# Performance work log

Measured on AMD Instinct MI355X. Metric: run time of the kernel, lower is better.

The kernel has to match this reference:

```python
"""Hybrid diffusion-backbone trunk over latent tokens with a context prefix.

Each layer is one post-normalised (DeepNorm) mixer sub-layer with adaLN modulation:
  u = x*(1+scale)+shift; one combined input projection feeds three parallel branches
  (A) grouped-query softmax attention with per-head RMS-normed q/k and 2-D axial rotary,
  (B) bidirectional multi-scale retention (chunkwise recurrent form),
  (C) bidirectional Mamba-2 SSD (grouped heads, centred depthwise conv on x/B/C, gated RMSNorm).
  Each branch has its own SiLU gate path, is projected to D_MODEL, merged by per-channel sigmoid
  gates computed from u, then passed through one output projection;
  x <- LayerNorm(alpha*x + gate*y).
Context tokens share all layer weights, are modulated by c_ctx, and read only context tokens;
latent tokens read all latent and all context tokens (recurrent scans start from the final context state).

Inputs: x (BATCH, SEQ, D_MODEL), c (BATCH, D_MODEL), ctx (BATCH, CTX_LEN, D_MODEL), c_ctx (D_MODEL,),
plus per-layer parameters stacked on a leading DEPTH axis.
Output: latent stream (BATCH, SEQ, D_MODEL).
"""
import jax, jax.numpy as jnp
from jax import lax
import numpy as np

D_MODEL = 2048
BATCH = 2
SEQ = 8192
DEPTH = 4

GRID_W = 64
CTX_LEN = 256

HEAD_DIM = 128
ATTN_HEADS = 8
ATTN_KV_HEADS = 2
ATTN_WIDTH = ATTN_HEADS * HEAD_DIM
ATTN_KV_WIDTH = ATTN_KV_HEADS * HEAD_DIM
Q_BLOCK = 128
ROPE_BASE = 10000.0

RET_HEADS = 4
RET_QK_DIM = 128
RET_V_DIM = 256
RET_QK_WIDTH = RET_HEADS * RET_QK_DIM
RET_V_WIDTH = RET_HEADS * RET_V_DIM

SSM_INNER = 1024
SSM_HEAD_DIM = 64
SSM_HEADS = SSM_INNER // SSM_HEAD_DIM
SSM_GROUPS = 2
SSM_HPG = SSM_HEADS // SSM_GROUPS
SSM_STATE = 128
SSM_CONV = 5
SSM_CONV_CH = SSM_INNER + 2 * SSM_GROUPS * SSM_STATE

CHUNK = 128
BRANCH_WIDTH = 1024
N_BRANCHES = 3

IN_SPLITS = (ATTN_WIDTH, ATTN_KV_WIDTH, ATTN_KV_WIDTH, ATTN_WIDTH,
             RET_QK_WIDTH, RET_QK_WIDTH, RET_V_WIDTH, RET_V_WIDTH,
             SSM_INNER, SSM_GROUPS * SSM_STATE, SSM_GROUPS * SSM_STATE,
             2 * SSM_HEADS, SSM_INNER,
             N_BRANCHES * D_MODEL)
IN_WIDTH = sum(IN_SPLITS)
IN_INDICES = [int(i) for i in np.cumsum(IN_SPLITS)[:-1]]

DEEPNORM_ALPHA = (2 * DEPTH) ** 0.25
DEEPNORM_BETA = (8 * DEPTH) ** -0.25
NORM_EPS = 1e-6


def _standardize(x):
    xf = x.astype(jnp.float32)
    mu = jnp.mean(xf, -1, keepdims=True)
    var = jnp.mean(jnp.square(xf - mu), -1, keepdims=True)
    return ((xf - mu) * lax.rsqrt(var + NORM_EPS)).astype(x.dtype)


def _layer_norm(x, g, b):
    return _standardize(x) * g + b


def _rms_normalize(x):
    xf = x.astype(jnp.float32)
    return (xf * lax.rsqrt(jnp.mean(xf * xf, -1, keepdims=True) + NORM_EPS)).astype(x.dtype)


def _axial_rope_tables(rows, dtype):
    row = jnp.repeat(jnp.arange(rows, dtype=jnp.float32), GRID_W)
    col = jnp.tile(jnp.arange(GRID_W, dtype=jnp.float32), rows)
    n_freq = HEAD_DIM // 4
    inv = ROPE_BASE ** (-jnp.arange(n_freq, dtype=jnp.float32) / n_freq)
    ang_r = row[:, None] * inv
    ang_c = col[:, None] * inv
    ang = jnp.concatenate([ang_r, ang_r, ang_c, ang_c], -1)
    return jnp.cos(ang).astype(dtype), jnp.sin(ang).astype(dtype)


def _apply_axial_rope(x, cos, sin):
    half = x.shape[-1] // 2
    quarter = half // 2
    def rot(z):
        return jnp.concatenate([-z[..., quarter:], z[..., :quarter]], -1)
    xrot = jnp.concatenate([rot(x[..., :half]), rot(x[..., half:])], -1)
    return x * cos[:, None, :] + xrot * sin[:, None, :]


def _dwconv(u, w, b):
    pad = (SSM_CONV - 1) // 2
    out = lax.conv_general_dilated(u, w[:, None, :], window_strides=(1,), padding=[(pad, pad)],
                                   dimension_numbers=('NWC', 'WIO', 'NWC'),
                                   feature_group_count=u.shape[-1])
    return out + b


def _attend_blocks(q, keys, vals):
    B, Lq, Hq, Dh = q.shape
    G = Hq // ATTN_KV_HEADS
    qb = q.reshape(B, Lq // Q_BLOCK, Q_BLOCK, ATTN_KV_HEADS, G, Dh).transpose(1, 0, 3, 4, 2, 5)
    scale = Dh ** -0.5
    def block(qblk):
        s = jnp.einsum('bhgqd,bkhd->bhgqk', qblk, keys).astype(jnp.float32) * scale
        p = jax.nn.softmax(s, axis=-1).astype(vals.dtype)
        return jnp.einsum('bhgqk,bkhd->bhgqd', p, vals)
    o = lax.map(block, qb)
    return o.transpose(1, 0, 4, 2, 3, 5).reshape(B, Lq, Hq * Dh)


def _chunked_scan(q, k, v, log_a, s0):
    '''Chunked linear recurrence h_t = exp(a_t) h_{t-1} + k_t^T v_t, y_t = q_t h_t.
    q, k (B, L, G, N); v (B, L, G, Hg, P); log_a (B, L, G, Hg) float32; s0 (B, G, Hg, N, P).'''
    B, L, G, N = q.shape
    nc = L // CHUNK
    def chunks(t):
        return jnp.moveaxis(t.reshape(B, nc, CHUNK, *t.shape[2:]), 1, 0)
    lower = jnp.tril(jnp.ones((CHUNK, CHUNK), dtype=bool))
    def body(state, inp):
        qc, kc, vc, ac = inp
        acum = jnp.cumsum(ac, axis=1)
        at = jnp.moveaxis(acum, 1, -1)
        diff = at[..., :, None] - at[..., None, :]
        decay = jnp.exp(jnp.where(lower, diff, -jnp.inf)).astype(vc.dtype)
        scores = jnp.einsum('bign,bjgn->bgij', qc, kc)
        y = jnp.einsum('bghij,bjghp->bighp', scores[:, :, None] * decay, vc)
        y = y + jnp.einsum('bign,bghnp->bighp', qc, state) * jnp.exp(acum)[..., None].astype(vc.dtype)
        last = acum[:, -1]
        w = jnp.exp(last[:, None] - acum).astype(vc.dtype)
        new = state * jnp.exp(last)[..., None, None].astype(state.dtype) \
            + jnp.einsum('bjgn,bjgh,bjghp->bghnp', kc, w, vc)
        return new, y
    s_final, ys = lax.scan(body, s0, (chunks(q), chunks(k), chunks(v), chunks(log_a)))
    y = jnp.moveaxis(ys, 0, 1).reshape(B, L, *v.shape[2:])
    return y, s_final


def _two_way(q, k, v_f, v_b, la_f, la_b, s0_f, s0_b):
    y_f, s_f = _chunked_scan(q, k, v_f, la_f, s0_f)
    fl = lambda t: jnp.flip(t, axis=1)
    y_b, s_b = _chunked_scan(fl(q), fl(k), fl(v_b), fl(la_b), s0_b)
    return y_f + fl(y_b), s_f, s_b


def _prepare(u, w_in, q_norm_w, k_norm_w, conv_w, conv_b, rope):
    B, L, _ = u.shape
    (aq, ak, av, ag, rq, rk, rv, rg, sx, sb, sc, sdt, sz, mg) = jnp.split(u @ w_in, IN_INDICES, axis=-1)
    aq = _rms_normalize(aq.reshape(B, L, ATTN_HEADS, HEAD_DIM)) * q_norm_w
    ak = _rms_normalize(ak.reshape(B, L, ATTN_KV_HEADS, HEAD_DIM)) * k_norm_w
    av = av.reshape(B, L, ATTN_KV_HEADS, HEAD_DIM)
    rq = rq.reshape(B, L, RET_HEADS, RET_QK_DIM)
    rk = rk.reshape(B, L, RET_HEADS, RET_QK_DIM) * (RET_QK_DIM ** -0.5)
    if rope is not None:
        cos, sin = rope
        aq, ak, rq, rk = (_apply_axial_rope(t, cos, sin) for t in (aq, ak, rq, rk))
    rv = rv.reshape(B, L, RET_HEADS, 1, RET_V_DIM)
    xbc = jax.nn.silu(_dwconv(jnp.concatenate([sx, sb, sc], -1), conv_w, conv_b))
    sx, sb, sc = jnp.split(xbc, [SSM_INNER, SSM_INNER + SSM_GROUPS * SSM_STATE], axis=-1)
    return {'aq': aq, 'ak': ak, 'av': av, 'ag': ag, 'rq': rq, 'rk': rk, 'rv': rv, 'rg': rg,
            'sx': sx, 'sb': sb, 'sc': sc, 'sdt': sdt, 'sz': sz, 'mg': mg}


def _retention(t, log_decay, s0_f, s0_b):
    B, L = t['rq'].shape[:2]
    la_f, la_b = (jnp.broadcast_to(log_decay[d].astype(jnp.float32)[:, None], (B, L, RET_HEADS, 1))
                  for d in range(2))
    return _two_way(t['rq'], t['rk'], t['rv'], t['rv'], la_f, la_b, s0_f, s0_b)


def _ssd(t, dt_bias, a_log, d_skip, s0_f, s0_b):
    B, L = t['sx'].shape[:2]
    x = t['sx'].reshape(B, L, SSM_GROUPS, SSM_HPG, SSM_HEAD_DIM)
    bm = t['sb'].reshape(B, L, SSM_GROUPS, SSM_STATE)
    cm = t['sc'].reshape(B, L, SSM_GROUPS, SSM_STATE)
    dt = jax.nn.softplus(t['sdt'].astype(jnp.float32).reshape(B, L, 2, SSM_HEADS)
                         + dt_bias.astype(jnp.float32))
    la = (dt * -jnp.exp(a_log.astype(jnp.float32))).reshape(B, L, 2, SSM_GROUPS, SSM_HPG)
    dt = dt.reshape(B, L, 2, SSM_GROUPS, SSM_HPG).astype(x.dtype)
    v_f = x * dt[:, :, 0, :, :, None]
    v_b = x * dt[:, :, 1, :, :, None]
    y, s_f, s_b = _two_way(cm, bm, v_f, v_b, la[:, :, 0], la[:, :, 1], s0_f, s0_b)
    y = y + d_skip.reshape(SSM_GROUPS, SSM_HPG, 1) * x
    return y, s_f, s_b


def _merge(t, attn, ret, ssm, ret_gn_w, ssm_norm_w, w_branch, w_out):
    B, L = attn.shape[:2]
    a = attn * jax.nn.silu(t['ag'])
    r = _standardize(ret.reshape(B, L, RET_HEADS, RET_V_DIM)).reshape(B, L, RET_V_WIDTH) \
        * ret_gn_w * jax.nn.silu(t['rg'])
    s = ssm.reshape(B, L, SSM_INNER) * jax.nn.silu(t['sz'])
    s = _rms_normalize(s.reshape(B, L, SSM_GROUPS, SSM_INNER // SSM_GROUPS)).reshape(B, L, SSM_INNER) * ssm_norm_w
    gates = jax.nn.sigmoid(t['mg'].reshape(B, L, N_BRANCHES, D_MODEL))
    merged = gates[:, :, 0] * (a @ w_branch[0]) + gates[:, :, 1] * (r @ w_branch[1]) \
        + gates[:, :, 2] * (s @ w_branch[2])
    return merged @ w_out


def _layer(x, xc, c, c_ctx, rope, ada_w, ada_b, w_in, q_norm_w, k_norm_w, ret_log_decay, ret_gn_w,
           conv_w, conv_b, dt_bias, a_log, d_skip, ssm_norm_w, w_branch, w_out, ln_g, ln_b, update_ctx):
    B = x.shape[0]
    shift, scale, gate = jnp.split(jax.nn.silu(c) @ ada_w + ada_b, 3, axis=-1)
    shift_c, scale_c, gate_c = jnp.split(jax.nn.silu(c_ctx) @ ada_w + ada_b, 3, axis=-1)
    u = x * (1 + scale[:, None]) + shift[:, None]
    uc = xc * (1 + scale_c) + shift_c
    t = _prepare(u, w_in, q_norm_w, k_norm_w, conv_w, conv_b, rope)
    tc = _prepare(uc, w_in, q_norm_w, k_norm_w, conv_w, conv_b, None)

    zr = jnp.zeros((B, RET_HEADS, 1, RET_QK_DIM, RET_V_DIM), x.dtype)
    zs = jnp.zeros((B, SSM_GROUPS, SSM_HPG, SSM_STATE, SSM_HEAD_DIM), x.dtype)
    ret_c, ret_sf, ret_sb = _retention(tc, ret_log_decay, zr, zr)
    ssm_c, ssm_sf, ssm_sb = _ssd(tc, dt_bias, a_log, d_skip, zs, zs)

    attn = _attend_blocks(t['aq'], jnp.concatenate([t['ak'], tc['ak']], axis=1),
                          jnp.concatenate([t['av'], tc['av']], axis=1))
    ret, _, _ = _retention(t, ret_log_decay, ret_sf, ret_sb)
    ssm, _, _ = _ssd(t, dt_bias, a_log, d_skip, ssm_sf, ssm_sb)
    y = _merge(t, attn, ret, ssm, ret_gn_w, ssm_norm_w, w_branch, w_out)
    x_new = _layer_norm(DEEPNORM_ALPHA * x + gate[:, None] * y, ln_g, ln_b)

    if update_ctx:
        attn_c = _attend_blocks(tc['aq'], tc['ak'], tc['av'])
        yc = _merge(tc, attn_c, ret_c, ssm_c, ret_gn_w, ssm_norm_w, w_branch, w_out)
        xc = _layer_norm(DEEPNORM_ALPHA * xc + gate_c * yc, ln_g, ln_b)
    return x_new, xc


def setup_inputs(seed: int = 0) -> dict:
    key = jax.random.key(seed)
    ks = jax.random.split(key, 24)
    f32 = jnp.float32
    def nrm(k, shape, s):
        return s * jax.random.normal(k, shape, f32)
    x = nrm(ks[0], (BATCH, SEQ, D_MODEL), 1.0)
    c = nrm(ks[1], (BATCH, D_MODEL), 1.0)
    ctx = nrm(ks[2], (BATCH, CTX_LEN, D_MODEL), 1.0)
    c_ctx = nrm(ks[3], (D_MODEL,), 1.0)
    ada_w = nrm(ks[4], (DEPTH, D_MODEL, 3 * D_MODEL), D_MODEL ** -0.5)
    ada_b = nrm(ks[5], (DEPTH, 3 * D_MODEL), 0.02)
    w_in = nrm(ks[6], (DEPTH, D_MODEL, IN_WIDTH), D_MODEL ** -0.5)
    attn_q_norm = 1.0 + nrm(ks[7], (DEPTH, HEAD_DIM), 0.02)
    attn_k_norm = 1.0 + nrm(ks[8], (DEPTH, HEAD_DIM), 0.02)
    base = jnp.log1p(-(2.0 ** (-5.0 - jnp.arange(RET_HEADS, dtype=f32))))
    ret_log_decay = base * (1.0 + nrm(ks[9], (DEPTH, 2, RET_HEADS), 0.05))
    ret_gn_w = 1.0 + nrm(ks[10], (DEPTH, RET_V_WIDTH), 0.02)
    ssm_conv_w = nrm(ks[11], (DEPTH, SSM_CONV, SSM_CONV_CH), SSM_CONV ** -0.5)
    ssm_conv_b = nrm(ks[12], (DEPTH, SSM_CONV_CH), 0.02)
    dt0 = jnp.exp(jax.random.uniform(ks[13], (DEPTH, 2, SSM_HEADS), f32, np.log(1e-3), np.log(1e-1)))
    ssm_dt_bias = dt0 + jnp.log(-jnp.expm1(-dt0))
    ssm_a_log = jnp.log(jax.random.uniform(ks[14], (DEPTH, 2, SSM_HEADS), f32, 1.0, 16.0))
    ssm_d = 1.0 + nrm(ks[15], (DEPTH, SSM_HEADS), 0.1)
    ssm_norm_w = 1.0 + nrm(ks[16], (DEPTH, SSM_INNER), 0.02)
    w_branch = nrm(ks[17], (DEPTH, N_BRANCHES, BRANCH_WIDTH, D_MODEL), DEEPNORM_BETA * BRANCH_WIDTH ** -0.5)
    w_out = nrm(ks[18], (DEPTH, D_MODEL, D_MODEL), DEEPNORM_BETA * D_MODEL ** -0.5)
    ln_g = 1.0 + nrm(ks[19], (DEPTH, D_MODEL), 0.02)
    ln_b = nrm(ks[20], (DEPTH, D_MODEL), 0.02)
    return {'x': x, 'c': c, 'ctx': ctx, 'c_ctx': c_ctx, 'ada_w': ada_w, 'ada_b': ada_b, 'w_in': w_in,
            'attn_q_norm': attn_q_norm, 'attn_k_norm': attn_k_norm, 'ret_log_decay': ret_log_decay,
            'ret_gn_w': ret_gn_w, 'ssm_conv_w': ssm_conv_w, 'ssm_conv_b': ssm_conv_b,
            'ssm_dt_bias': ssm_dt_bias, 'ssm_a_log': ssm_a_log, 'ssm_d': ssm_d, 'ssm_norm_w': ssm_norm_w,
            'w_branch': w_branch, 'w_out': w_out, 'ln_g': ln_g, 'ln_b': ln_b}


def reference(x, c, ctx, c_ctx, ada_w, ada_b, w_in, attn_q_norm, attn_k_norm, ret_log_decay, ret_gn_w,
              ssm_conv_w, ssm_conv_b, ssm_dt_bias, ssm_a_log, ssm_d, ssm_norm_w, w_branch, w_out,
              ln_g, ln_b):
    rows = x.shape[1] // GRID_W
    rope = _axial_rope_tables(rows, x.dtype)
    xc = ctx
    for l in range(DEPTH):
        x, xc = _layer(x, xc, c, c_ctx, rope, ada_w[l], ada_b[l], w_in[l], attn_q_norm[l], attn_k_norm[l],
                       ret_log_decay[l], ret_gn_w[l], ssm_conv_w[l], ssm_conv_b[l], ssm_dt_bias[l],
                       ssm_a_log[l], ssm_d[l], ssm_norm_w[l], w_branch[l], w_out[l], ln_g[l], ln_b[l],
                       l < DEPTH - 1)
    return x
```

## Files before the change

kernel.hip:

```cpp
#include <hip/hip_runtime.h>
#include <hip/hip_bf16.h>
#include <hip/hip_cooperative_groups.h>
#include <cstdio>
#include <cstdint>
namespace cg = cooperative_groups;

typedef unsigned short bf16_t;
typedef short bf16x8 __attribute__((ext_vector_type(8)));
typedef short s16x4 __attribute__((ext_vector_type(4)));
typedef float f32x4 __attribute__((ext_vector_type(4)));
typedef unsigned u32x4 __attribute__((ext_vector_type(4)));
typedef unsigned u32x2 __attribute__((ext_vector_type(2)));

constexpr int NBATCH = 2, LSEQ = 8192, CTXL = 256, LT = LSEQ + CTXL  , MROWS = NBATCH * LT  , DM = 2048, DEPTH = 4;
constexpr int INW = 14368, NTC = 14592  ;
constexpr int C_AQ = 0, C_AK = 1024, C_AV = 1280, C_AG = 1536, C_RQ = 2560, C_RK = 3072, C_RV = 3584, C_RG = 4608, C_SX = 5632, C_SZ = 7168, C_MG = 8192, C_DT = 14336;
constexpr int XBCW = 1536, NCH = 66  ;
constexpr float NEPS = 1e-6f, DN_ALPHA = 1.6817928305074290f  ;
#ifndef REP_INPROJ
#define REP_INPROJ 1
#endif
#ifndef REP_ATTN
#define REP_ATTN 1
#endif
#ifndef REP_SOUT
#define REP_SOUT 1
#endif
#ifndef REP_AONLY
#define REP_AONLY 1
#endif
#ifndef REP_G23
#define REP_G23 1
#endif
#ifndef REP_SYNC
#define REP_SYNC 0
#endif
#ifndef REP_LN
#define REP_LN 1
#endif
constexpr int LDS_BYTES = 152 * 1024 + 256;

constexpr size_t al256(size_t x) { return (x + 255) / 256 * 256; }
constexpr size_t SZ_WIN = (size_t)NTC * DM * 2, SZ_WBR = (size_t)3 * DM * 1024 * 2, SZ_WOUT = (size_t)DM * DM * 2;
constexpr size_t WS_WIN = 0;
constexpr size_t WS_WBR = WS_WIN + DEPTH * SZ_WIN;
constexpr size_t WS_WOUT = WS_WBR + DEPTH * SZ_WBR;
constexpr size_t WS_T = WS_WOUT + DEPTH * SZ_WOUT;
constexpr size_t WS_XBC = WS_T + (size_t)MROWS * NTC * 2;
constexpr size_t WS_U = WS_XBC + (size_t)MROWS * XBCW * 2;
constexpr size_t WS_XR = WS_U + (size_t)MROWS * DM * 2;
constexpr size_t WS_BR = WS_XR + (size_t)MROWS * DM * 4;
constexpr size_t WS_MG = WS_BR + (size_t)3 * MROWS * 1024 * 2;
constexpr size_t WS_KC = WS_MG + (size_t)MROWS * DM * 2;
constexpr size_t WS_VC = WS_KC + (size_t)NBATCH * 2 * LT * 128 * 2;
constexpr size_t WS_ST = WS_VC + (size_t)NBATCH * 2 * LT * 128 * 2;
constexpr size_t WS_DT = WS_ST + (size_t)NBATCH * NCH * 32 * 2 * 8192 * 2;
constexpr size_t WS_CT = WS_DT + (size_t)MROWS * 32 * 4;
constexpr size_t WS_ADAP = al256(WS_CT + (size_t)NBATCH * NCH * 32 * 2 * 4);
constexpr size_t WS_MOD = WS_ADAP + (size_t)16 * DEPTH * 3 * 6144 * 4;
constexpr size_t WS_ROPE = WS_MOD + (size_t)DEPTH * 3 * 6144 * 4;
constexpr size_t WS_SSQ = WS_ROPE + (size_t)128 * 32 * 2 * 4;
constexpr size_t WS_BAR = al256(WS_SSQ + (size_t)MROWS * 4 * 4);
constexpr size_t WS_END = WS_BAR + 16384;

struct Params {
    const float *x, *c, *ctx, *c_ctx, *ada_w, *ada_b, *w_in, *qn, *kn, *rld, *rgn, *cw, *cb, *dtb, *alog, *dsk, *snw, *wbr, *wout, *lng, *lnb;
    float* out; unsigned char* ws;
};

__device__ __forceinline__ float bf2f(bf16_t v) { return __uint_as_float(((unsigned)v) << 16); }
__device__ __forceinline__ float bflo(unsigned w) { return __uint_as_float(w << 16); }
__device__ __forceinline__ float bfhi(unsigned w) { return __uint_as_float(w & 0xffff0000u); }
__device__ __forceinline__ unsigned cvt_pk(float lo, float hi) { unsigned r; asm volatile("v_cvt_pk_bf16_f32 %0, %1, %2" : "=v"(r) : "v"(lo), "v"(hi)); return r; }
__device__ __forceinline__ bf16_t f2bf(float f) { return (bf16_t)(cvt_pk(f, 0.f) & 0xffffu); }
__device__ __forceinline__ float rcp_f(float x) { return __builtin_amdgcn_rcpf(x); }
__device__ __forceinline__ float silu_f(float x) { return x * rcp_f(1.f + __expf(-x)); }
__device__ __forceinline__ bf16x8 pack8(const float* v) { u32x4 w = {cvt_pk(v[0], v[1]), cvt_pk(v[2], v[3]), cvt_pk(v[4], v[5]), cvt_pk(v[6], v[7])}; return *reinterpret_cast<bf16x8*>(&w); }
__device__ __forceinline__ void unpack8(bf16x8 x, float* v) { u32x4 w = *reinterpret_cast<u32x4*>(&x);
    v[0] = bflo(w.x); v[1] = bfhi(w.x); v[2] = bflo(w.y); v[3] = bfhi(w.y); v[4] = bflo(w.z); v[5] = bfhi(w.z); v[6] = bflo(w.w); v[7] = bfhi(w.w); }
__device__ __forceinline__ float wave_sum(float v) {
#pragma unroll
    for (int o = 32; o >= 1; o >>= 1) v += __shfl_xor(v, o);
    return v; }
__device__ __forceinline__ int tid_() { int t = threadIdx.x; asm volatile("" : "+v"(t)); return t; }

namespace pg8 {
#define PG8_LAS __attribute__((address_space(3)))
constexpr int BM = 256, BK = 64, HALF = 128, HTB = HALF * BK * 2  , STAGE_BYTES = 8 * HTB;
__device__ __forceinline__ int lds_byte(int r, int c) { const int st = (r >> 4) * 2 + (c >> 5), rr = r & 15, cc = c & 31, ob = rr * 64 + cc * 2; return st * 1024 + (ob ^ (((ob >> 9) & 1) << 5)); }
__device__ __forceinline__ void stage_rc(int b, int& R, int& C) { const int st = b / 1024, sb = b % 1024, swz = sb ^ (((sb >> 9) & 1) << 5); R = (st >> 1) * 16 + swz / 64; C = (st & 1) * 32 + (swz % 64) / 2; }
__device__ __forceinline__ int perm32(int rho) { const int n = rho >> 4, i = rho & 15; return 8 * (i >> 2) + 4 * n + (i & 3); }
struct Unit { int pm, pn, seg; };
struct Gemm { const bf16_t* A; const bf16_t* Bt; int K, ld; size_t segA, segB, half; };

struct StaticOrder {
    int nM, nN, nwg, G, c;
    __device__ void init(int nM_, int nN_, int G_, int c_) { nM = nM_; nN = nN_; nwg = nM * nN; G = G_; c = c_; }
    __device__ bool next(int i, Unit& u) const {
        const long L = (long)i * G + c; if (L >= nwg) return false;
        int wgid = (int)L; { const int q = nwg / 8, r = nwg % 8, xcd = wgid % 8, off = wgid / 8; wgid = (xcd < r ? xcd * (q + 1) : r * (q + 1) + (xcd - r) * q) + off; }
        const int nig = 8 * nN, gid = wgid / nig, fm = gid * 8, gsz = (nM - fm) < 8 ? (nM - fm) : 8;
        u.pm = fm + ((wgid % nig) % gsz); u.pn = (wgid % nig) / gsz; u.seg = 0; return true;
    }
};
struct TileSegOrder {
    int ntiles, nseg, G, c, skipctx;
    __device__ void init(int nMt, int nseg_, int G_, int c_, int skipctx_) { ntiles = nMt * 8; nseg = nseg_; G = G_; c = c_; skipctx = skipctx_; }
    __device__ bool next(int i, Unit& u) const {
        const int ir = i / nseg; int pm, pn;
        if (G == 256) { const int x = c & 7, j = c >> 3; pm = ir * 32 + x * 4 + (j >> 3); pn = j & 7; if (pm * 8 >= ntiles) return false; }
        else { const long t = (long)ir * G + c; if (t >= ntiles) return false; pm = (int)t / 8; pn = (int)t % 8; }
        if (skipctx && pm >= 32) pm += 1;
        u.pm = pm; u.pn = pn; u.seg = i % nseg; return true;
    }
};

struct EpiT {
    static constexpr bool PERM = true;
    bf16_t* O;
    __device__ __forceinline__ bool operator()(f32x4 (&acc)[2][2][4][2], const Unit& u, int wr, int wc, int fr, int fq) const {
        const int row0 = u.pm * BM + wr * 64 + fr, col0 = u.pn * BM + wc * 32 + 8 * fq;
        const bool isgate = (u.pn >= C_MG / 256) && (u.pn < C_DT / 256);
#pragma unroll
        for (int ai = 0; ai < 2; ++ai)
#pragma unroll
            for (int m = 0; m < 4; ++m) { bf16_t* rowp = O + (size_t)(row0 + ai * HALF + m * 16) * NTC + col0;
#pragma unroll
                for (int bj = 0; bj < 2; ++bj) { f32x4 v0 = acc[ai][bj][m][0], v1 = acc[ai][bj][m][1];
                    if (isgate) {
#pragma unroll
                        for (int e = 0; e < 4; ++e) { v0[e] = rcp_f(1.f + __expf(-v0[e])); v1[e] = rcp_f(1.f + __expf(-v1[e])); } }
                    u32x4 w; w.x = cvt_pk(v0[0], v0[1]); w.y = cvt_pk(v0[2], v0[3]); w.z = cvt_pk(v1[0], v1[1]); w.w = cvt_pk(v1[2], v1[3]);
                    *(u32x4*)(rowp + bj * HALF) = w; } }
        return true;
    }
};
struct EpiGate {
    static constexpr bool PERM = true;
    const bf16_t* T; bf16_t* O; const float* SSQ;
    __device__ __forceinline__ bool operator()(f32x4 (&acc)[2][2][4][2], const Unit& u, int wr, int wc, int fr, int fq) const {
        const int seg = u.seg;
        if (seg == 0 || seg == 2) return false;
        const int row0 = u.pm * BM + wr * 64 + fr, col0 = u.pn * BM + wc * 32 + 8 * fq;
#pragma unroll
        for (int ai = 0; ai < 2; ++ai)
#pragma unroll
            for (int m = 0; m < 4; ++m) { const int row = row0 + ai * HALF + m * 16; const bf16_t* gp = T + (size_t)row * NTC + C_MG + col0;
                const f32x4 sq = *(const f32x4*)(SSQ + (size_t)row * 4);
                const float rho0 = rsqrtf((sq[0] + sq[1]) * (1.f / 512.f) + NEPS), rho1 = rsqrtf((sq[2] + sq[3]) * (1.f / 512.f) + NEPS);
#pragma unroll
                for (int bj = 0; bj < 2; ++bj) {
                    float f[8];
                    if (seg == 1) { float x[8], y[8]; unpack8(*(const bf16x8*)(gp + bj * HALF), x); unpack8(*(const bf16x8*)(gp + DM + bj * HALF), y);
#pragma unroll
                        for (int e = 0; e < 8; ++e) f[e] = x[e] * rcp_f(y[e]);
                    } else if (seg == 3) { float x[8], y[8]; unpack8(*(const bf16x8*)(gp + DM + bj * HALF), x); unpack8(*(const bf16x8*)(gp + 2 * DM + bj * HALF), y);
#pragma unroll
                        for (int e = 0; e < 8; ++e) f[e] = x[e] * rcp_f(y[e] * rho0);
                    } else if (seg == 4) { const float q = rho0 * rcp_f(rho1);
#pragma unroll
                        for (int e = 0; e < 8; ++e) f[e] = q;
                    } else { float x[8]; unpack8(*(const bf16x8*)(gp + 2 * DM + bj * HALF), x);
#pragma unroll
                        for (int e = 0; e < 8; ++e) f[e] = rho1 * x[e];
                    }
                    f32x4 v0 = acc[ai][bj][m][0], v1 = acc[ai][bj][m][1];
#pragma unroll
                    for (int e = 0; e < 4; ++e) { v0[e] *= f[e]; v1[e] *= f[4 + e]; }
                    acc[ai][bj][m][0] = v0; acc[ai][bj][m][1] = v1;
                    if (seg == 5) { u32x4 w; w.x = cvt_pk(v0[0], v0[1]); w.y = cvt_pk(v0[2], v0[3]); w.z = cvt_pk(v1[0], v1[1]); w.w = cvt_pk(v1[2], v1[3]);
                        *(u32x4*)(O + (size_t)row * DM + col0 + bj * HALF) = w; }
                } }
        return seg == 5;
    }
};
struct EpiOut {
    static constexpr bool PERM = false;
    const float* XR; const float* gate; float* V;
    __device__ __forceinline__ bool operator()(f32x4 (&acc)[2][2][4][2], const Unit& u, int wr, int wc, int fr, int fq) const {
        const int row0 = u.pm * BM + wr * 64 + fr, col0 = u.pn * BM + wc * 32 + 4 * fq;
        const int set = (u.pm % 33 == 32) ? 2 : u.pm / 33;
        const float* gp = gate + set * 6144 + col0;
        f32x4 gv[2][2];
#pragma unroll
        for (int bj = 0; bj < 2; ++bj)
#pragma unroll
            for (int n = 0; n < 2; ++n) gv[bj][n] = *(const f32x4*)(gp + bj * HALF + n * 16);
#pragma unroll
        for (int ai = 0; ai < 2; ++ai)
#pragma unroll
            for (int m = 0; m < 4; ++m) { const size_t ro = (size_t)(row0 + ai * HALF + m * 16) * DM + col0;
#pragma unroll
                for (int bj = 0; bj < 2; ++bj)
#pragma unroll
                    for (int n = 0; n < 2; ++n) { const f32x4 xv = *(const f32x4*)(XR + ro + bj * HALF + n * 16);
                        *(f32x4*)(V + ro + bj * HALF + n * 16) = xv * DN_ALPHA + gv[bj][n] * acc[ai][bj][m][n]; } }
        return true;
    }
};

template <class Epi, class Sched>
__device__ __forceinline__ void gemm_phase(PG8_LAS unsigned char* lds, const Gemm g, const Sched& S, const Epi& E) {
    const int tid = tid_(), wid = __builtin_amdgcn_readfirstlane(tid >> 6), lane = tid & 63, wr = wid >> 2, wc = wid & 3, fr = lane & 15, fq = lane >> 4;
    const int K = g.K, nt = K / BK;
    unsigned voffA[2], voffB[2];
#pragma unroll
    for (int i = 0; i < 2; ++i) { int R, C; stage_rc(tid * 16 + i * 8192, R, C); const int Rb = Epi::PERM ? ((R & ~31) + perm32(R & 31)) : R;
        voffA[i] = (unsigned)(R * g.ld + C) * 2u; voffB[i] = (unsigned)(Rb * g.ld + C) * 2u; }
    const size_t kstep = (size_t)(BK * 2);
    const size_t hstep = (size_t)HALF * g.ld * 2;
    const size_t tstep = 2 * hstep;
    const unsigned ldsw = (unsigned)wid * 1024u;
    const int aoff = lds_byte(wr * 64 + fr, fq * 8), boff = lds_byte(wc * 32 + fr, fq * 8);
#define PG8_SA(b, h) (((b) * 2 + (h)) * HTB)
#define PG8_SB(b, h) ((4 + (b) * 2 + (h)) * HTB)
#define PG8_STAGE(bufoff, gbase, voff) do { _Pragma("unroll") for (int _i = 0; _i < 2; ++_i) \
        __builtin_amdgcn_global_load_lds((const unsigned*)((const char*)(gbase) + (voff)[_i]), (PG8_LAS unsigned*)(lds + (bufoff) + ldsw + _i * 8192), 16, 0, 0); } while (0)
#define PG8_LDA(dst, b, h) do { _Pragma("unroll") for (int m = 0; m < 4; ++m) _Pragma("unroll") for (int k = 0; k < 2; ++k) dst[m][k] = *(const PG8_LAS bf16x8*)(lds + PG8_SA(b, h) + aoff + m * 2048 + k * 1024); } while (0)
#define PG8_LDB(dst, b, h) do { _Pragma("unroll") for (int n = 0; n < 2; ++n) _Pragma("unroll") for (int k = 0; k < 2; ++k) dst[n][k] = *(const PG8_LAS bf16x8*)(lds + PG8_SB(b, h) + boff + n * 2048 + k * 1024); } while (0)
#define PG8_MMA(ai, bj, At, Bt) do { __builtin_amdgcn_s_setprio(1); _Pragma("unroll") for (int m = 0; m < 4; ++m) _Pragma("unroll") for (int n = 0; n < 2; ++n) _Pragma("unroll") for (int k = 0; k < 2; ++k) \
        acc[ai][bj][m][n] = __builtin_amdgcn_mfma_f32_16x16x32_bf16(Bt[n][k], At[m][k], acc[ai][bj][m][n], 0, 0, 0); __builtin_amdgcn_s_setprio(0); } while (0)
#define PG8_WAIT_V(n) asm volatile("s_waitcnt vmcnt(" #n ")" ::: "memory")
#define PG8_WAIT_L(n) asm volatile("s_waitcnt lgkmcnt(" #n ")" ::: "memory")
#define PG8_BAR __builtin_amdgcn_s_barrier()
#define PG8_SCHED __builtin_amdgcn_sched_barrier(0)
    Unit cur, nxt; int ui = 0;
    if (!S.next(0, cur)) return;
    f32x4 acc[2][2][4][2];
#pragma unroll
    for (int a = 0; a < 2; ++a)
#pragma unroll
        for (int b = 0; b < 2; ++b)
#pragma unroll
            for (int m = 0; m < 4; ++m)
#pragma unroll
                for (int n = 0; n < 2; ++n) acc[a][b][m][n] = (f32x4){0.f, 0.f, 0.f, 0.f};
    bf16x8 At[4][2], B0[2][2], B1[2][2];
    const char* cA = (const char*)g.A + (size_t)cur.pm * tstep + (size_t)(cur.seg >> 1) * g.segA + (size_t)(cur.seg & 1) * g.half; const char* cB = (const char*)g.Bt + (size_t)cur.pn * tstep + (size_t)(cur.seg >> 1) * g.segB + (size_t)(cur.seg & 1) * g.half;
    PG8_STAGE(PG8_SB(0, 0), cB, voffB); PG8_STAGE(PG8_SA(0, 0), cA, voffA); PG8_STAGE(PG8_SB(0, 1), cB + hstep, voffB); PG8_STAGE(PG8_SA(0, 1), cA + hstep, voffA);
    if (wr == 1) PG8_BAR;
    PG8_WAIT_V(4); PG8_BAR;
    PG8_STAGE(PG8_SB(1, 0), cB + kstep, voffB); PG8_STAGE(PG8_SA(1, 0), cA + kstep, voffA); PG8_STAGE(PG8_SB(1, 1), cB + hstep + kstep, voffB);
    PG8_WAIT_V(6); PG8_BAR;
    for (;;) {
        const bool has_next = S.next(ui + 1, nxt);
        const char* nA = has_next ? (const char*)g.A + (size_t)nxt.pm * tstep + (size_t)(nxt.seg >> 1) * g.segA + (size_t)(nxt.seg & 1) * g.half : cA; const char* nB = has_next ? (const char*)g.Bt + (size_t)nxt.pn * tstep + (size_t)(nxt.seg >> 1) * g.segB + (size_t)(nxt.seg & 1) * g.half : cB;
        for (int t = 0; t < nt; t += 2) {
            const bool last = (t == nt - 2);
            const char* a1 = cA + (size_t)(t + 1) * kstep;
            const char* a2 = last ? nA : cA + (size_t)(t + 2) * kstep; const char* b2 = last ? nB : cB + (size_t)(t + 2) * kstep;
            const char* a3 = a2 + kstep; const char* b3 = b2 + kstep;

            PG8_LDB(B0, 0, 0); PG8_SCHED; PG8_LDA(At, 0, 0); PG8_STAGE(PG8_SA(1, 1), a1 + hstep, voffA);
            PG8_WAIT_L(8); PG8_BAR; PG8_WAIT_L(0); PG8_MMA(0, 0, At, B0); PG8_BAR; PG8_SCHED;
            PG8_LDB(B1, 0, 1); PG8_STAGE(PG8_SB(0, 0), b2, voffB);
            PG8_BAR; PG8_WAIT_L(0); PG8_MMA(0, 1, At, B1); PG8_BAR;
            PG8_LDA(At, 0, 1); PG8_STAGE(PG8_SA(0, 0), a2, voffA);
            PG8_BAR; PG8_WAIT_L(0); PG8_MMA(1, 0, At, B0); PG8_BAR; PG8_SCHED;
            PG8_STAGE(PG8_SB(0, 1), b2 + hstep, voffB);
            PG8_WAIT_V(6); PG8_BAR; PG8_MMA(1, 1, At, B1); PG8_BAR;
            PG8_LDB(B0, 1, 0); PG8_SCHED; PG8_LDA(At, 1, 0); PG8_STAGE(PG8_SA(0, 1), a2 + hstep, voffA);
            PG8_WAIT_L(8); PG8_BAR; PG8_WAIT_L(0); PG8_MMA(0, 0, At, B0); PG8_BAR; PG8_SCHED;
            PG8_LDB(B1, 1, 1); PG8_STAGE(PG8_SB(1, 0), b3, voffB);
            PG8_BAR; PG8_WAIT_L(0); PG8_MMA(0, 1, At, B1); PG8_BAR;
            PG8_LDA(At, 1, 1); PG8_STAGE(PG8_SA(1, 0), a3, voffA);
            PG8_BAR; PG8_WAIT_L(0); PG8_MMA(1, 0, At, B0); PG8_BAR; PG8_SCHED;
            PG8_STAGE(PG8_SB(1, 1), b3 + hstep, voffB);
            PG8_WAIT_V(6); PG8_BAR; PG8_MMA(1, 1, At, B1); PG8_BAR;
        }
        const bool rst = E(acc, cur, wr, wc, fr, fq);
        if (!has_next) break;
        if (rst) {
#pragma unroll
        for (int a = 0; a < 2; ++a)
#pragma unroll
            for (int b = 0; b < 2; ++b)
#pragma unroll
                for (int m = 0; m < 4; ++m)
#pragma unroll
                    for (int n = 0; n < 2; ++n) acc[a][b][m][n] = (f32x4){0.f, 0.f, 0.f, 0.f};
        }
        cur = nxt; cA = nA; cB = nB; ++ui;
    }
    PG8_WAIT_V(0);
    if (wr == 0) PG8_BAR;
    PG8_BAR;
#undef PG8_SA
#undef PG8_SB
#undef PG8_STAGE
#undef PG8_LDA
#undef PG8_LDB
#undef PG8_MMA
#undef PG8_WAIT_V
#undef PG8_WAIT_L
#undef PG8_BAR
#undef PG8_SCHED
}
}

namespace att {
using bf16 = __hip_bfloat16;
constexpr int D = 128, NW = 8, QBLK = 32, KVBLK = 64;
constexpr float SCALE = 0.088388347648318440f;
constexpr float THR = 8.f;
constexpr int SDEPTH = 2;
constexpr int LDQ = NTC, LDK = 128, LDO = 1024;
constexpr size_t SHM_V = KVBLK * D * 2, SHM_K = KVBLK * D * 2, SHM_ATTN = 2 * SHM_V + 2 * SHM_K + NW * 64 * 4;
using bf16x8 = __attribute__((ext_vector_type(8))) short;
using s16x4  = __attribute__((ext_vector_type(4))) short;
using f32x16 = __attribute__((ext_vector_type(16))) float;
using f32x8  = __attribute__((ext_vector_type(8))) float;
using u32x4  = __attribute__((ext_vector_type(4))) unsigned;
#define KSWZ(row, colB) ((row) * 256 + ((colB) ^ (((row) & 7) << 4)))
#define SBAR() __builtin_amdgcn_sched_barrier(0)
__device__ __forceinline__ int crow(int r, int hi) { return (r & 3) + 8 * (r >> 2) + 4 * hi; }
__device__ __forceinline__ unsigned cvtpk(float lo, float hi) {
  unsigned r; asm volatile("v_cvt_pk_bf16_f32 %0, %1, %2" : "=v"(r) : "v"(lo), "v"(hi)); return r;
}
template <typename TIn> struct Stage;
template <> struct Stage<bf16>  { using T = bf16x8;
  __device__ static __forceinline__ T ld8(const bf16* p) { return *reinterpret_cast<const bf16x8*>(p); }
  __device__ static __forceinline__ bf16x8 tobf(T x) { return x; } };
template <> struct Stage<float> { using T = f32x8;
  __device__ static __forceinline__ T ld8(const float* p) { return *reinterpret_cast<const f32x8*>(p); }
  __device__ static __forceinline__ bf16x8 tobf(T x) {
    u32x4 w = {cvtpk(x[0], x[1]), cvtpk(x[2], x[3]), cvtpk(x[4], x[5]), cvtpk(x[6], x[7])}; return *reinterpret_cast<bf16x8*>(&w); } };

__device__ __forceinline__ void partialSM(f32x16& p0, f32x16& p1, float& m_reg, float& mn, float& alpha) {
  constexpr float C = SCALE * 1.4426950408889634f;
  float pmax = p0[0]; for (int r = 1; r < 16; ++r) pmax = fmaxf(pmax, p0[r]); for (int r = 0; r < 16; ++r) pmax = fmaxf(pmax, p1[r]);
  { auto rr = __builtin_amdgcn_permlane32_swap(__float_as_uint(pmax), __float_as_uint(pmax), false, false);
    pmax = fmaxf(__uint_as_float(rr[0]), __uint_as_float(rr[1])); }
  if (__builtin_expect(__all(pmax - m_reg <= THR / SCALE), 1)) { mn = m_reg; alpha = 1.f; }
  else { mn = fmaxf(m_reg, pmax); alpha = __builtin_amdgcn_exp2f((m_reg - mn) * C); m_reg = mn; }
  float mnC = -mn * C;
  for (int r = 0; r < 16; ++r) p0[r] = fmaf(p0[r], C, mnC); for (int r = 0; r < 16; ++r) p1[r] = fmaf(p1[r], C, mnC);
  for (int r = 0; r < 16; ++r) p0[r] = __builtin_amdgcn_exp2f(p0[r]);
}
__device__ __forceinline__ void finishSM(f32x16& p0, f32x16& p1, float alpha, float& l_reg, bf16x8& pa0, bf16x8& pa1, bf16x8& pa2, bf16x8& pa3) {
  for (int r = 0; r < 16; ++r) p1[r] = __builtin_amdgcn_exp2f(p1[r]);
  float ps = 0; for (int r = 0; r < 16; ++r) ps += p0[r]; for (int r = 0; r < 16; ++r) ps += p1[r];
  { auto rr = __builtin_amdgcn_permlane32_swap(__float_as_uint(ps), __float_as_uint(ps), false, false);
    ps = __uint_as_float(rr[0]) + __uint_as_float(rr[1]); }
  l_reg = l_reg * alpha + ps;
#define PK4(P, BASE, OUT) do { unsigned a0 = cvtpk(P[BASE + 0], P[BASE + 1]), a1 = cvtpk(P[BASE + 2], P[BASE + 3]);   \
    unsigned b0 = cvtpk(P[BASE + 4], P[BASE + 5]), b1 = cvtpk(P[BASE + 6], P[BASE + 7]);                              \
    auto r0 = __builtin_amdgcn_permlane32_swap(a0, b0, false, false); auto r1 = __builtin_amdgcn_permlane32_swap(a1, b1, false, false); \
    u32x4 w = {r0[0], r1[0], r0[1], r1[1]}; OUT = *reinterpret_cast<bf16x8*>(&w); } while (0)
  PK4(p0, 0, pa0); PK4(p0, 8, pa1); PK4(p1, 0, pa2); PK4(p1, 8, pa3);
#undef PK4
}
__device__ __forceinline__ void qkt(f32x16& p0, f32x16& p1, const bf16* Ks, const bf16x8* qr, int r32, int hi) {
  p0 = f32x16{}; p1 = f32x16{};
  for (int d0 = 0; d0 < 8; ++d0) { int cb = (d0 * 16 + hi * 8) * 2;
    bf16x8 b0 = *reinterpret_cast<const bf16x8*>((const char*)Ks + KSWZ(r32, cb));
    bf16x8 b1 = *reinterpret_cast<const bf16x8*>((const char*)Ks + KSWZ(32 + r32, cb));
    p0 = __builtin_amdgcn_mfma_f32_32x32x16_bf16(b0, qr[d0], p0, 0, 0, 0);
    p1 = __builtin_amdgcn_mfma_f32_32x32x16_bf16(b1, qr[d0], p1, 0, 0, 0); }
}
__device__ __forceinline__ int v_st(int k, int c) { const int kk = (k & ~0xC) | ((k & 4) << 1) | ((k & 8) >> 1); return ((kk >> 3) * 4 + (c >> 5)) * 512 + ((kk & 7) * 32 + (c & 31)) * 2; }
__device__ __forceinline__ int v_rd_base(int lane) { return ((lane & 3) << 3) | (((lane >> 2) & 3) << 6) | (((lane >> 4) & 1) << 5) | (((lane >> 5) & 1) << 8); }
constexpr int v_rd_off(int d0, int ks, int half) { return d0 * 512 + ks * 4096 + half * 2048; }
template <int OFF> __device__ __forceinline__ s16x4 tr_read(int vb) {
  s16x4 r; asm volatile("ds_read_b64_tr_b16 %0, %1 offset:%2" : "=&v"(r) : "v"(vb), "i"(OFF) : "memory"); return r;
}
template <int D0> __device__ __forceinline__ void pv_one(f32x16& od, int vb, bf16x8 pa0, bf16x8 pa1, bf16x8 pa2, bf16x8 pa3) {
  const s16x4 l0 = tr_read<v_rd_off(D0, 0, 0)>(vb), h0 = tr_read<v_rd_off(D0, 0, 1)>(vb), l1 = tr_read<v_rd_off(D0, 1, 0)>(vb), h1 = tr_read<v_rd_off(D0, 1, 1)>(vb);
  const s16x4 l2 = tr_read<v_rd_off(D0, 2, 0)>(vb), h2 = tr_read<v_rd_off(D0, 2, 1)>(vb), l3 = tr_read<v_rd_off(D0, 3, 0)>(vb), h3 = tr_read<v_rd_off(D0, 3, 1)>(vb);
  asm volatile("s_waitcnt lgkmcnt(0)" ::: "memory"); SBAR();
#define PK(L, H) (bf16x8){L[0], L[1], L[2], L[3], H[0], H[1], H[2], H[3]}
  od = __builtin_amdgcn_mfma_f32_32x32x16_bf16(pa0, PK(l0, h0), od, 0, 0, 0);
  od = __builtin_amdgcn_mfma_f32_32x32x16_bf16(pa1, PK(l1, h1), od, 0, 0, 0);
  od = __builtin_amdgcn_mfma_f32_32x32x16_bf16(pa2, PK(l2, h2), od, 0, 0, 0);
  od = __builtin_amdgcn_mfma_f32_32x32x16_bf16(pa3, PK(l3, h3), od, 0, 0, 0);
#undef PK
}
__device__ __forceinline__ void pv_d0(f32x16* o, int vb, bf16x8 pa0, bf16x8 pa1, bf16x8 pa2, bf16x8 pa3) {
  pv_one<0>(o[0], vb, pa0, pa1, pa2, pa3); pv_one<1>(o[1], vb, pa0, pa1, pa2, pa3); pv_one<2>(o[2], vb, pa0, pa1, pa2, pa3); pv_one<3>(o[3], vb, pa0, pa1, pa2, pa3);
}

template <typename TQ>
__device__ __forceinline__ void attn_dense_body(const TQ* __restrict__ Qb, const bf16* __restrict__ Kh, const bf16* __restrict__ Vh,
                                                unsigned short* __restrict__ Ob, const unsigned short* __restrict__ Gb, int seq, char* lds) {
  using St = Stage<bf16>; using SQ = Stage<TQ>;
  const int tid = tid_(), wid = __builtin_amdgcn_readfirstlane(tid >> 6), lane = tid & 63, r32 = lane & 31, hi = lane >> 5;
  bf16* V_lds = (bf16*)lds; bf16* K_lds = (bf16*)(lds + 2 * SHM_V);
  float* ws = (float*)(lds + 2 * SHM_V + 2 * SHM_K) + wid * 64; float* li_l = ws; float* al_l = ws + 32;
  float m_reg = -1e30f, l_reg = 0; f32x16 o[4] = {}; bf16x8 qr[8];
  const TQ* Qw = Qb + (long)(wid * QBLK + r32) * LDQ + hi * 8;
#pragma unroll
  for (int d0 = 0; d0 < 8; ++d0) qr[d0] = SQ::tobf(SQ::ld8(Qw + d0 * 16));
  const int sr = tid >> 4, sc = (tid & 15) * 8, vst0 = v_st(sr, sc), vst1 = v_st(32 + sr, sc);
  const int vb0 = (int)(uintptr_t)V_lds + v_rd_base(lane);
  struct { typename St::T vs0, vs1, ks0, ks1; } sr_[SDEPTH];
#define SLOAD(i, k0) do { sr_[i].vs0 = St::ld8(&Vh[(long)((k0) + sr) * LDK + sc]); sr_[i].vs1 = St::ld8(&Vh[(long)((k0) + 32 + sr) * LDK + sc]); \
    sr_[i].ks0 = St::ld8(&Kh[(long)((k0) + sr) * LDK + sc]); sr_[i].ks1 = St::ld8(&Kh[(long)((k0) + 32 + sr) * LDK + sc]); } while (0)
#define SWRITE(b, i) do { *(bf16x8*)((char*)V_lds + (b) * SHM_V + vst0) = St::tobf(sr_[i].vs0);          \
    *(bf16x8*)((char*)V_lds + (b) * SHM_V + vst1) = St::tobf(sr_[i].vs1); int kc = sc * 2;               \
    *(bf16x8*)((char*)K_lds + (b) * SHM_K + KSWZ(sr, kc)) = St::tobf(sr_[i].ks0);                       \
    *(bf16x8*)((char*)K_lds + (b) * SHM_K + KSWZ(32 + sr, kc)) = St::tobf(sr_[i].ks1); } while (0)
#define SWAIT() do { if constexpr (SDEPTH == 2) asm volatile("s_waitcnt vmcnt(4)" ::: "memory"); else asm volatile("s_waitcnt vmcnt(0)" ::: "memory"); } while (0)
#define RESC(a) do { if (__any((a) < 1.f)) { if (hi == 0) al_l[r32] = (a); asm volatile("s_waitcnt lgkmcnt(0)" ::: "memory"); \
    for (int d = 0; d < 4; ++d) for (int r = 0; r < 16; ++r) o[d][r] *= al_l[crow(r, hi)]; } } while (0)
  f32x16 pA0, pA1, pB0, pB1; float mnA, mnB, alA, alB; bf16x8 pa0, pa1, pa2, pa3; const int NT = seq / KVBLK;
  constexpr int SE = 0, SO = SDEPTH - 1;
  SLOAD(SE, 0); asm volatile("s_waitcnt vmcnt(0)" ::: "memory"); SWRITE(0, SE); __syncthreads();
  qkt(pA0, pA1, K_lds, qr, r32, hi); partialSM(pA0, pA1, m_reg, mnA, alA);
  SLOAD(SO, KVBLK); if constexpr (SDEPTH == 2) { if (2 < NT) SLOAD(SE, 2 * KVBLK); }
  SWAIT(); SWRITE(1, SO); __syncthreads();
  for (int j = 1; j + 1 < NT; j += 2) {
    SBAR(); qkt(pB0, pB1, (bf16*)((char*)K_lds + SHM_K), qr, r32, hi);
    finishSM(pA0, pA1, alA, l_reg, pa0, pa1, pa2, pa3); SBAR();
    SLOAD(SO, (j + SDEPTH) * KVBLK); SBAR();
    pv_d0(o, vb0, pa0, pa1, pa2, pa3); partialSM(pB0, pB1, m_reg, mnB, alB);
    __syncthreads(); SWAIT(); SWRITE(0, SE);
    RESC(alB); __syncthreads();
    SBAR(); qkt(pA0, pA1, K_lds, qr, r32, hi);
    finishSM(pB0, pB1, alB, l_reg, pa0, pa1, pa2, pa3); SBAR();
    if (SDEPTH == 1 || j + 3 < NT) SLOAD(SE, (j + 1 + SDEPTH) * KVBLK); SBAR();
    pv_d0(o, vb0 + (int)SHM_V, pa0, pa1, pa2, pa3); partialSM(pA0, pA1, m_reg, mnA, alA);
    __syncthreads(); SWAIT(); SWRITE(1, SO);
    RESC(alA); __syncthreads();
  }
  SBAR(); qkt(pB0, pB1, (bf16*)((char*)K_lds + SHM_K), qr, r32, hi);
  finishSM(pA0, pA1, alA, l_reg, pa0, pa1, pa2, pa3); SBAR();
  pv_d0(o, vb0, pa0, pa1, pa2, pa3); partialSM(pB0, pB1, m_reg, mnB, alB);
  __syncthreads(); RESC(alB);
  finishSM(pB0, pB1, alB, l_reg, pa0, pa1, pa2, pa3); SBAR();
  pv_d0(o, vb0 + (int)SHM_V, pa0, pa1, pa2, pa3);
  if (hi == 0) li_l[r32] = l_reg; asm volatile("s_waitcnt lgkmcnt(0)" ::: "memory");
  float rli[16];
#pragma unroll
  for (int r = 0; r < 16; ++r) rli[r] = __builtin_amdgcn_rcpf(li_l[crow(r, hi)]);
  unsigned short* Ow = Ob + (long)(wid * QBLK) * LDO; const unsigned short* Gw = Gb + (long)(wid * QBLK) * LDQ;
#pragma unroll
  for (int r = 0; r < 16; ++r) { int orow = crow(r, hi);
#pragma unroll
    for (int d0 = 0; d0 < 4; ++d0) { const float gx = __uint_as_float(((unsigned)Gw[(long)orow * LDQ + d0 * 32 + r32]) << 16);
      const float val = o[d0][r] * rli[r] * (gx * __builtin_amdgcn_rcpf(1.f + __expf(-gx)));
      Ow[(long)orow * LDO + d0 * 32 + r32] = (unsigned short)(cvtpk(val, 0.f) & 0xffffu); } }
#undef SLOAD
#undef SWRITE
#undef SWAIT
#undef RESC
}
}

#define XB_TMO      128
#define XB_XCNT(j)  (256  + 64 * (j))
#define XB_XSUB(j)  (1280 + 64 * (j))
#define XB_XGEN(j)  (2304 + 64 * (j))
#define XB_TOP      3328
#define XB_TOPGEN   3392
#define XCD_BAR_WORDS 3456
#define XB_SPIN_CAP (1u << 18)
#define XLAS __attribute__((address_space(3)))

__device__ __forceinline__ unsigned xb_ld(unsigned* p)              { return __hip_atomic_load(p, __ATOMIC_RELAXED, __HIP_MEMORY_SCOPE_AGENT); }
__device__ __forceinline__ unsigned xb_add(unsigned* p, unsigned v) { return __hip_atomic_fetch_add(p, v, __ATOMIC_RELAXED, __HIP_MEMORY_SCOPE_AGENT); }
__device__ __forceinline__ unsigned xb_xcc_id() { return (unsigned)__builtin_amdgcn_s_getreg((3 << 11) | 20) & 0xFu; }
#define XB_SPIN(cond, bar) do { unsigned _sp = 0; while (cond) { __builtin_amdgcn_s_sleep(1); \
    if ((++_sp & 255u) == 0u) { if (xb_ld(&(bar)[XB_TMO])) break; if (_sp > XB_SPIN_CAP) { atomicAdd(&(bar)[XB_TMO], 1u); break; } } } } while (0)

struct XcdBarrier {
    unsigned* bar; unsigned x;
    volatile XLAS unsigned* st;
};

__device__ __forceinline__ XcdBarrier xcd_barrier_post(unsigned* bar, volatile XLAS unsigned* st) {
    XcdBarrier b; b.bar = bar; b.x = xb_xcc_id(); b.st = st;
    if (tid_() == 0) (void)xb_add(&bar[XB_XCNT(b.x)], 1u);
    return b;
}
__device__ __forceinline__ void xcd_barrier_complete(unsigned* bar, unsigned x, unsigned& nloc, unsigned& nx) {
    const unsigned G = gridDim.x * gridDim.y * gridDim.z;
    unsigned sum, cnt, mine, sp = 0u;
    for (;;) {
        sum = 0u; cnt = 0u; mine = 0u;
#pragma unroll
        for (unsigned j = 0; j < 16; ++j) { const unsigned c = xb_ld(&bar[XB_XCNT(j)]); sum += c; cnt += (c > 0u) ? 1u : 0u; mine = (j == x) ? c : mine; }
        if (sum == G) break;
        __builtin_amdgcn_s_sleep(1);
        if ((++sp & 255u) == 0u) { if (xb_ld(&bar[XB_TMO])) break; if (sp > XB_SPIN_CAP) { atomicAdd(&bar[XB_TMO], 1u); break; } }
    }
    nloc = mine > 0u ? mine : 1u; nx = cnt > 0u ? cnt : 1u;
}

__device__ __forceinline__ void xcd_barrier(const XcdBarrier& b) {
    asm volatile("s_waitcnt vmcnt(0)" ::: "memory");
    __syncthreads();
    if (tid_() == 0) {
        unsigned* bar = b.bar;
        __builtin_amdgcn_s_waitcnt(0);
        unsigned nloc = b.st[0], nx = b.st[1];
        if (nloc == 0u) { xcd_barrier_complete(bar, b.x, nloc, nx); b.st[0] = nloc; b.st[1] = nx; }
        const unsigned old = xb_add(&bar[XB_XSUB(b.x)], 1u);
        const unsigned gen = old / nloc;
        if (old + 1u == (gen + 1u) * nloc) {
            __builtin_amdgcn_fence(__ATOMIC_RELEASE, "agent");
            asm volatile("s_waitcnt vmcnt(0)" ::: "memory");
            const unsigned og = xb_add(&bar[XB_TOP], 1u);
            const unsigned tg = og / nx;
            if (og + 1u == (tg + 1u) * nx) xb_add(&bar[XB_TOPGEN], 1u);
            else XB_SPIN(xb_ld(&bar[XB_TOPGEN]) == tg, bar);
            __builtin_amdgcn_fence(__ATOMIC_ACQUIRE, "agent");
            xb_add(&bar[XB_XGEN(b.x)], 1u);
            asm volatile("s_waitcnt vmcnt(0)" ::: "memory");
        } else {
            XB_SPIN(xb_ld(&bar[XB_XGEN(b.x)]) == gen, bar);
            __builtin_amdgcn_fence(__ATOMIC_ACQUIRE, "agent");
            asm volatile("s_waitcnt vmcnt(0)" ::: "memory");
        }
    }
    __syncthreads();
}


__device__ __forceinline__ s16x4 tr_rd(unsigned addr) { s16x4 r; asm volatile("ds_read_b64_tr_b16 %0, %1" : "=&v"(r) : "v"(addr) : "memory"); return r; }
#define LGKM0() do { asm volatile("s_waitcnt lgkmcnt(0)" ::: "memory"); __builtin_amdgcn_sched_barrier(0); } while (0)
#define MK8(L, H) (bf16x8){L[0], L[1], L[2], L[3], H[0], H[1], H[2], H[3]}
#define MFMA16(a, b, c) __builtin_amdgcn_mfma_f32_16x16x32_bf16(a, b, c, 0, 0, 0)

__constant__ double ROPE_INV[32] = {1.0, 0.7498942093324559, 0.5623413251903491, 0.4216965034285822, 0.31622776601683794, 0.23713737056616552, 0.1778279410038923, 0.1333521432163324,
    0.1, 0.07498942093324558, 0.05623413251903491, 0.042169650342858224, 0.03162277660168379, 0.023713737056616554, 0.01778279410038923, 0.01333521432163324,
    0.01, 0.007498942093324558, 0.005623413251903491, 0.004216965034285823, 0.0031622776601683794, 0.0023713737056616554, 0.0017782794100389228, 0.001333521432163324,
    0.001, 0.0007498942093324559, 0.0005623413251903491, 0.00042169650342858224, 0.00031622776601683794, 0.00023713737056616554, 0.00017782794100389227, 0.0001333521432163324};

__device__ __forceinline__ int win_src_col(int n) { return n < 7168 ? n : (n < 14336 ? n + 32 : (n < 14368 ? n - 7168 : -1)); }

struct TrJob { const float* W; bf16_t* WT; const float* rs; int ldw, K, n0, k0; bool isin; };
__device__ __forceinline__ void tr_decode(const Params& p, int it, TrJob& j) {
    constexpr int PER_L = 3648 + 768 + 512;
    const int l = it / PER_L, r = it % PER_L;
    bf16_t* WIN = (bf16_t*)(p.ws + WS_WIN); bf16_t* WBR = (bf16_t*)(p.ws + WS_WBR); bf16_t* WOUT = (bf16_t*)(p.ws + WS_WOUT);
    if (r < 3648) { j.W = p.w_in + (size_t)l * DM * INW; j.ldw = INW; j.isin = true; j.WT = WIN + (size_t)l * NTC * DM; j.K = DM; j.n0 = (r % 114) * 128; j.k0 = (r / 114) * 64; j.rs = nullptr; }
    else if (r < 3648 + 768) { const int r2 = r - 3648, br = r2 / 256, r3 = r2 % 256; j.W = p.wbr + (size_t)(l * 3 + br) * 1024 * DM; j.ldw = DM; j.isin = false; j.WT = WBR + (size_t)(l * 3 + br) * DM * 1024; j.K = 1024;
        j.n0 = (r3 % 16) * 128; j.k0 = (r3 / 16) * 64; j.rs = br == 1 ? p.rgn + l * 1024 : br == 2 ? p.snw + l * 1024 : nullptr; }
    else { const int r2 = r - 4416; j.W = p.wout + (size_t)l * DM * DM; j.ldw = DM; j.isin = false; j.WT = WOUT + (size_t)l * DM * DM; j.K = DM; j.n0 = (r2 % 16) * 128; j.k0 = (r2 / 16) * 64; j.rs = nullptr; }
}
__device__ __forceinline__ void tr_load(const TrJob& j, int tid, f32x4 (&v)[4]) {
    const int kl = tid >> 3, n16 = (tid & 7) * 16;
#pragma unroll
    for (int h = 0; h < 2; ++h) { const int n = j.n0 + n16 + 8 * h; const int sn = j.isin ? win_src_col(n) : n;
        if (sn >= 0) { const float* sp = j.W + (size_t)(j.k0 + kl) * j.ldw + sn; v[2 * h] = *(const f32x4*)sp; v[2 * h + 1] = *(const f32x4*)(sp + 4); }
        else { v[2 * h] = (f32x4){0.f, 0.f, 0.f, 0.f}; v[2 * h + 1] = (f32x4){0.f, 0.f, 0.f, 0.f}; } }
    if (j.rs) { const float rs = j.rs[j.k0 + kl];
#pragma unroll
        for (int q = 0; q < 4; ++q) v[q] *= rs; }
}

__device__ void phase0(const Params& p, unsigned char* smem) {
    float* tile = (float*)smem;
    const int G = gridDim.x, tid = tid_();
    constexpr int NTR = DEPTH * (3648 + 768 + 512);
    {
        TrJob cur, nxt; f32x4 v[4], vn[4];
        int it = blockIdx.x;
        if (it < NTR) { tr_decode(p, it, cur); tr_load(cur, tid, v); }
        for (; it < NTR; it += G) {
            const bool hn = it + G < NTR;
            if (hn) { tr_decode(p, it + G, nxt); tr_load(nxt, tid, vn); }
            { const int kl = tid >> 3, n16 = (tid & 7) * 16; float* tp = tile + kl * 129 + n16;
#pragma unroll
              for (int q = 0; q < 4; ++q) { tp[4 * q] = v[q][0]; tp[4 * q + 1] = v[q][1]; tp[4 * q + 2] = v[q][2]; tp[4 * q + 3] = v[q][3]; } }
            __syncthreads();
            { const int nl = tid >> 2, k16 = (tid & 3) * 16; float o[16];
#pragma unroll
              for (int e = 0; e < 16; ++e) o[e] = tile[(k16 + e) * 129 + nl];
              bf16_t* dp = cur.WT + (size_t)(cur.n0 + nl) * cur.K + cur.k0 + k16;
              *(bf16x8*)dp = pack8(o); *(bf16x8*)(dp + 8) = pack8(o + 8); }
            __syncthreads();
            if (hn) { cur = nxt;
#pragma unroll
                for (int q = 0; q < 4; ++q) v[q] = vn[q]; }
        }
    }
    float* ADAP = (float*)(p.ws + WS_ADAP);
    for (int ia = blockIdx.x; ia < DEPTH * 192; ia += G) {
        const int l = ia / 192, r = ia % 192, cch = r % 12, ks = r / 12;
        __syncthreads();
        if (tid < 384) { const int s = tid >> 7, i = tid & 127; const float cv = s < 2 ? p.c[s * DM + ks * 128 + i] : p.c_ctx[ks * 128 + i]; tile[tid] = silu_f(cv); }
        __syncthreads();
        const int col = cch * 512 + tid; const float* wp = p.ada_w + ((size_t)l * DM + ks * 128) * 6144 + col;
        float a0 = 0.f, a1 = 0.f, a2 = 0.f;
#pragma unroll 8
        for (int kk = 0; kk < 128; ++kk) { const float w = wp[(size_t)kk * 6144]; a0 += tile[kk] * w; a1 += tile[128 + kk] * w; a2 += tile[256 + kk] * w; }
        float* op = ADAP + ((size_t)(ks * DEPTH + l) * 3) * 6144 + col;
        op[0] = a0; op[6144] = a1; op[2 * 6144] = a2;
    }
    float* ROPE = (float*)(p.ws + WS_ROPE);
    for (int ir = blockIdx.x; ir < 8; ir += G) {
        const int idx = ir * 512 + tid, pos = idx >> 5, f = idx & 31;
        const double ang = (double)pos * ROPE_INV[f];
        const double kq = rint(ang * 0.63661977236758134308);
        double rr = fma(-kq, 1.5707963267948966192, ang); rr = fma(-kq, 6.123233995736766036e-17, rr);
        const double r2 = rr * rr;
        double sn = 1.0 / 6227020800.0; sn = sn * r2 - 1.0 / 39916800.0; sn = sn * r2 + 1.0 / 362880.0; sn = sn * r2 - 1.0 / 5040.0; sn = sn * r2 + 1.0 / 120.0; sn = sn * r2 - 1.0 / 6.0; sn = sn * r2 + 1.0; sn *= rr;
        double cs = -1.0 / 87178291200.0; cs = cs * r2 + 1.0 / 479001600.0; cs = cs * r2 - 1.0 / 3628800.0; cs = cs * r2 + 1.0 / 40320.0; cs = cs * r2 - 1.0 / 720.0; cs = cs * r2 + 1.0 / 24.0; cs = cs * r2 - 0.5; cs = cs * r2 + 1.0;
        const int q = ((int)kq) & 3;
        const double c_ = (q == 0) ? cs : (q == 1) ? -sn : (q == 2) ? -cs : sn;
        const double s_ = (q == 0) ? sn : (q == 1) ? cs : (q == 2) ? -sn : -cs;
        ROPE[idx * 2] = (float)c_; ROPE[idx * 2 + 1] = (float)s_;
    }
}

__device__ void phase0b(const Params& p) {
    const float* ADAP = (const float*)(p.ws + WS_ADAP); float* MOD = (float*)(p.ws + WS_MOD);
    for (int idx = blockIdx.x * 512 + tid_(); idx < DEPTH * 3 * 6144; idx += gridDim.x * 512) {
        const int l = idx / 18432, s = (idx / 6144) % 3, col = idx % 6144;
        float a = p.ada_b[l * 6144 + col];
#pragma unroll
        for (int ks = 0; ks < 16; ++ks) a += ADAP[((size_t)(ks * DEPTH + l) * 3 + s) * 6144 + col];
        MOD[idx] = a;
    }
}

__device__ void phase0c(const Params& p) {
    const float* MOD = (const float*)(p.ws + WS_MOD); float* XR = (float*)(p.ws + WS_XR); bf16_t* U = (bf16_t*)(p.ws + WS_U);
    const int wid = tid_() >> 6, lane = tid_() & 63;
    for (int r = blockIdx.x * 8 + wid; r < MROWS; r += gridDim.x * 8) {
        const int b = r / LT, t = r % LT;
        const float* src = t < LSEQ ? p.x + ((size_t)b * LSEQ + t) * DM : p.ctx + ((size_t)b * CTXL + (t - LSEQ)) * DM;
        const float* md = MOD + (t < LSEQ ? b : 2) * 6144;
#pragma unroll
        for (int i = 0; i < 8; ++i) { const int col = (i * 64 + lane) * 4;
            const f32x4 v = *(const f32x4*)(src + col), sh = *(const f32x4*)(md + col), sc = *(const f32x4*)(md + 2048 + col);
            *(f32x4*)(XR + (size_t)r * DM + col) = v;
            const f32x4 u = v * (sc + 1.f) + sh;
            u32x2 w; w.x = cvt_pk(u[0], u[1]); w.y = cvt_pk(u[2], u[3]); *(u32x2*)(U + (size_t)r * DM + col) = w; }
    }
}

__device__ void phase_ln(const Params& p, int l) {
    const float* MOD = (const float*)(p.ws + WS_MOD); float* XR = (float*)(p.ws + WS_XR); bf16_t* U = (bf16_t*)(p.ws + WS_U); const float* VB = (const float*)(p.ws + WS_T);
    const float* g = p.lng + l * DM; const float* bb = p.lnb + l * DM;
    const bool last = (l == DEPTH - 1);
    const int wid = tid_() >> 6, lane = tid_() & 63;
    for (int r = blockIdx.x * 8 + wid; r < MROWS; r += gridDim.x * 8) {
        const int b = r / LT, t = r % LT;
        if (last && t >= LSEQ) continue;
        f32x4 v[8]; float s = 0.f;
#pragma unroll
        for (int i = 0; i < 8; ++i) { v[i] = *(const f32x4*)(VB + (size_t)r * DM + (i * 64 + lane) * 4); s += (v[i][0] + v[i][1]) + (v[i][2] + v[i][3]); }
        const float mu = wave_sum(s) * (1.f / DM); float q = 0.f;
#pragma unroll
        for (int i = 0; i < 8; ++i) { const f32x4 d = v[i] - mu; q += (d[0] * d[0] + d[1] * d[1]) + (d[2] * d[2] + d[3] * d[3]); }
        const float rstd = rsqrtf(wave_sum(q) * (1.f / DM) + NEPS);
        const float* md = MOD + ((size_t)((last ? l : l + 1) * 3) + (t < LSEQ ? b : 2)) * 6144;
#pragma unroll
        for (int i = 0; i < 8; ++i) { const int col = (i * 64 + lane) * 4;
            const f32x4 y = (v[i] - mu) * rstd * *(const f32x4*)(g + col) + *(const f32x4*)(bb + col);
            if (last) { *(f32x4*)(p.out + ((size_t)b * LSEQ + t) * DM + col) = y; }
            else { *(f32x4*)(XR + (size_t)r * DM + col) = y;
                const f32x4 u = y * (*(const f32x4*)(md + 2048 + col) + 1.f) + *(const f32x4*)(md + col);
                u32x2 w; w.x = cvt_pk(u[0], u[1]); w.y = cvt_pk(u[2], u[3]); *(u32x2*)(U + (size_t)r * DM + col) = w; } }
    }
}

__device__ void phase_prep(const Params& p, int l) {
    bf16_t* T = (bf16_t*)(p.ws + WS_T); bf16_t* XBC = (bf16_t*)(p.ws + WS_XBC); bf16_t* KC = (bf16_t*)(p.ws + WS_KC); bf16_t* VC = (bf16_t*)(p.ws + WS_VC);
    float* DT = (float*)(p.ws + WS_DT); const float* ROPE = (const float*)(p.ws + WS_ROPE);
    const int tid = tid_(), wid = tid >> 6, lane = tid & 63, G = gridDim.x;
    {
        const float qw0 = p.qn[l * 128 + 2 * lane], qw1 = p.qn[l * 128 + 2 * lane + 1], kw0 = p.kn[l * 128 + 2 * lane], kw1 = p.kn[l * 128 + 2 * lane + 1];
        const float dtb = p.dtb[l * 32 + (lane & 31)];
        const float sgn = (lane & 16) ? 1.f : -1.f;
        for (int r = blockIdx.x * 8 + wid; r < MROWS; r += G * 8) {
            const int b = r / LT, t = r % LT;
            float c0 = 1.f, s0 = 0.f, c1 = 1.f, s1 = 0.f;
            if (t < LSEQ) { const int pos = lane < 32 ? (t >> 6) : (t & 63); const int f0 = (2 * lane) & 31;
                const f32x4 cs = *(const f32x4*)(ROPE + (pos * 32 + f0) * 2); c0 = cs[0]; s0 = cs[1]; c1 = cs[2]; s1 = cs[3]; }
            bf16_t* Tr = T + (size_t)r * NTC;
#pragma unroll
            for (int hh = 0; hh < 20; ++hh) {
                const int col = hh < 8 ? C_AQ + hh * 128 : hh < 10 ? C_AK + (hh - 8) * 128 : hh < 14 ? C_RQ + (hh - 10) * 128 : hh < 18 ? C_RK + (hh - 14) * 128 : C_AV + (hh - 18) * 128;
                const unsigned w = *(const unsigned*)(Tr + col + 2 * lane);
                if (hh >= 18) { *(unsigned*)(VC + ((size_t)(b * 2 + (hh - 18)) * LT + t) * 128 + 2 * lane) = w; continue; }
                float y0 = bflo(w), y1 = bfhi(w);
                if (hh < 10) { const float ss = wave_sum(y0 * y0 + y1 * y1); const float rs = rsqrtf(ss * (1.f / 128.f) + NEPS);
                    y0 *= rs * (hh < 8 ? qw0 : kw0); y1 *= rs * (hh < 8 ? qw1 : kw1); }
                if (hh >= 14) { y0 *= 0.08838834764831845f; y1 *= 0.08838834764831845f; }
                const float p0 = __shfl_xor(y0, 16), p1 = __shfl_xor(y1, 16);
                const unsigned ow = cvt_pk(y0 * c0 + sgn * p0 * s0, y1 * c1 + sgn * p1 * s1);
                if (hh >= 8 && hh < 10) *(unsigned*)(KC + ((size_t)(b * 2 + (hh - 8)) * LT + t) * 128 + 2 * lane) = ow;
                else *(unsigned*)(Tr + col + 2 * lane) = ow;
            }
            if (lane < 32) { const float xv = bf2f(Tr[C_DT + lane]) + dtb; DT[(size_t)r * 32 + lane] = xv > 20.f ? xv : log1pf(__expf(xv)); }
        }
    }
    {
        const float* cw = p.cw + (size_t)l * 5 * XBCW; const float* cb = p.cb + (size_t)l * XBCW;
        for (int unit = blockIdx.x * 512 + tid; unit < (MROWS / 16) * 192; unit += G * 512) {
            const int range = unit / 192, ch = (unit % 192) * 8, r0 = range * 16, t0 = r0 % LT;
            const int seq_lo = r0 - t0 + (t0 < LSEQ ? 0 : LSEQ), seq_hi = seq_lo + (t0 < LSEQ ? LSEQ : CTXL);
            float w[5][8], bias[8];
#pragma unroll
            for (int k = 0; k < 5; ++k) { const f32x4 a = *(const f32x4*)(cw + k * XBCW + ch), bq = *(const f32x4*)(cw + k * XBCW + ch + 4);
                w[k][0] = a[0]; w[k][1] = a[1]; w[k][2] = a[2]; w[k][3] = a[3]; w[k][4] = bq[0]; w[k][5] = bq[1]; w[k][6] = bq[2]; w[k][7] = bq[3]; }
            { const f32x4 a = *(const f32x4*)(cb + ch), bq = *(const f32x4*)(cb + ch + 4);
                bias[0] = a[0]; bias[1] = a[1]; bias[2] = a[2]; bias[3] = a[3]; bias[4] = bq[0]; bias[5] = bq[1]; bias[6] = bq[2]; bias[7] = bq[3]; }
            bf16x8 win[20];
#pragma unroll
            for (int i = 0; i < 20; ++i) { const int rr = r0 - 2 + i; bf16x8 z = {0, 0, 0, 0, 0, 0, 0, 0};
                win[i] = (rr >= seq_lo && rr < seq_hi) ? *(const bf16x8*)(T + (size_t)rr * NTC + C_SX + ch) : z; }
#pragma unroll
            for (int i = 0; i < 16; ++i) { float acc[8];
#pragma unroll
                for (int e = 0; e < 8; ++e) acc[e] = bias[e];
#pragma unroll
                for (int k = 0; k < 5; ++k) { float xv[8]; unpack8(win[i + k], xv);
#pragma unroll
                    for (int e = 0; e < 8; ++e) acc[e] += w[k][e] * xv[e]; }
#pragma unroll
                for (int e = 0; e < 8; ++e) acc[e] = silu_f(acc[e]);
                *(bf16x8*)(XBC + (size_t)(r0 + i) * XBCW + ch) = pack8(acc); }
        }
    }
}

__device__ __forceinline__ void scan_prologue(const Params& p, int l, int kind, int r0, int vw, int wid, int lane, float* arrA, float* arrD, float& tot0, float& tot1) {
    const float* DT = (const float*)(p.ws + WS_DT);
#pragma unroll
    for (int d = 0; d < 2; ++d) {
        float la0, la1, d0v = 1.f, d1v = 1.f;
        if (kind < 2) { const int h = 2 * kind + (vw >> 2); la0 = la1 = p.rld[(l * 2 + d) * 4 + h]; }
        else { const int hh = (kind - 2) * 8 + vw; const float A = -__expf(p.alog[(l * 2 + d) * 16 + hh]);
            d0v = DT[(size_t)(r0 + 2 * lane) * 32 + d * 16 + hh]; d1v = DT[(size_t)(r0 + 2 * lane + 1) * 32 + d * 16 + hh]; la0 = A * d0v; la1 = A * d1v; }
        float inc = la0 + la1;
#pragma unroll
        for (int off = 1; off < 64; off <<= 1) { const float tv = __shfl_up(inc, off); if (lane >= off) inc += tv; }
        const float tot = __shfl(inc, 63);
        const float pi1 = inc, pi0 = inc - la1;
        float a0, a1; if (d == 0) { a0 = pi0; a1 = pi1; } else { a0 = tot - pi0 + la0; a1 = tot - pi1 + la1; }
        float* A_ = arrA + (d * 8 + wid) * 128; A_[2 * lane] = a0; A_[2 * lane + 1] = a1;
        float* D_ = arrD + (d * 8 + wid) * 128; D_[2 * lane] = d0v; D_[2 * lane + 1] = d1v;
        if (d == 0) tot0 = tot; else tot1 = tot;
    }
}

__device__ void scan_local_item(const Params& p, int l, int item, unsigned char* smem) {
    const bf16_t* T = (const bf16_t*)(p.ws + WS_T); const bf16_t* XBC = (const bf16_t*)(p.ws + WS_XBC); bf16_t* ST = (bf16_t*)(p.ws + WS_ST); float* CT = (float*)(p.ws + WS_CT);
    const int tid = tid_(), wid = __builtin_amdgcn_readfirstlane(tid >> 6), lane = tid & 63, li = lane & 15, quad = lane >> 4;
    const int ph = item & 1, kind = (item >> 1) & 3, bc = item >> 3, b = bc / NCH, cc = bc % NCH, r0 = b * LT + cc * 128, sub = kind & 1; const bool isret = kind < 2;
    constexpr int KS_STR = 272, XS_STR = 528;
    unsigned char* Ks = smem; unsigned char* Xs = smem + 34816; float* arrA = (float*)(smem + 102400); float* arrD = (float*)(smem + 110592);
    const int vw = 4 * ph + (wid >> 1), pt0 = 2 * (wid & 1);
    __syncthreads();
    for (int q = tid; q < 2048; q += 512) { const int row = q >> 4, c8 = (q & 15) * 8;
        const bf16_t* src = isret ? T + (size_t)(r0 + row) * NTC + C_RK + (2 * sub + ph) * 128 + c8 : XBC + (size_t)(r0 + row) * XBCW + 1024 + sub * 128 + c8;
        *(bf16x8*)(Ks + row * KS_STR + c8 * 2) = *(const bf16x8*)src; }
    for (int q = tid; q < 4096; q += 512) { const int row = q >> 5, c8 = (q & 31) * 8;
        const bf16_t* src = isret ? T + (size_t)(r0 + row) * NTC + C_RV + sub * 512 + ph * 256 + c8 : XBC + (size_t)(r0 + row) * XBCW + sub * 512 + ph * 256 + c8;
        *(bf16x8*)(Xs + row * XS_STR + c8 * 2) = *(const bf16x8*)src; }
    float tot0, tot1; scan_prologue(p, l, kind, r0, vw, wid, lane, arrA, arrD, tot0, tot1);
    const int vh = (isret ? 0 : 16) + 8 * sub + vw;
    if (lane == 0 && (wid & 1) == 0) { CT[((size_t)(b * NCH + cc) * 32 + vh) * 2] = tot0; CT[((size_t)(b * NCH + cc) * 32 + vh) * 2 + 1] = tot1; }
#pragma unroll
    for (int d = 0; d < 2; ++d) { float* A_ = arrA + (d * 8 + wid) * 128; float* D_ = arrD + (d * 8 + wid) * 128; const float tt = d ? tot1 : tot0;
        D_[lane] = __expf(tt - A_[lane]) * D_[lane]; D_[lane + 64] = __expf(tt - A_[lane + 64]) * D_[lane + 64]; }
    __syncthreads();
    const unsigned ksb = (unsigned)(uintptr_t)Ks, xsb = (unsigned)(uintptr_t)Xs;
    const int trq = li >> 2, trp = li & 3;
#pragma unroll 1
    for (int d = 0; d < 2; ++d) {
        f32x4 acc[2][8];
#pragma unroll
        for (int a = 0; a < 2; ++a)
#pragma unroll
            for (int n = 0; n < 8; ++n) acc[a][n] = (f32x4){0.f, 0.f, 0.f, 0.f};
#pragma unroll 1
        for (int ks = 0; ks < 4; ++ks) {
            const int j0 = 32 * ks;
            const float* cfp = arrD + (d * 8 + wid) * 128 + j0 + 8 * quad;
            const f32x4 cfa = *(const f32x4*)cfp, cfb = *(const f32x4*)(cfp + 4);
            s16x4 xl[2], xh[2], kl[8], kh[8];
#pragma unroll
            for (int pt = 0; pt < 2; ++pt) { const unsigned ad = xsb + (j0 + 8 * quad + trq) * XS_STR + ((wid >> 1) * 64 + 16 * (pt0 + pt) + 4 * trp) * 2; xl[pt] = tr_rd(ad); xh[pt] = tr_rd(ad + 4 * XS_STR); }
#pragma unroll
            for (int nt = 0; nt < 8; ++nt) { const unsigned ad = ksb + (j0 + 8 * quad + trq) * KS_STR + (16 * nt + 4 * trp) * 2; kl[nt] = tr_rd(ad); kh[nt] = tr_rd(ad + 4 * KS_STR); }
            LGKM0();
            bf16x8 af[2];
#pragma unroll
            for (int pt = 0; pt < 2; ++pt) { float v[8]; unpack8(MK8(xl[pt], xh[pt]), v);
                v[0] *= cfa[0]; v[1] *= cfa[1]; v[2] *= cfa[2]; v[3] *= cfa[3]; v[4] *= cfb[0]; v[5] *= cfb[1]; v[6] *= cfb[2]; v[7] *= cfb[3]; af[pt] = pack8(v); }
#pragma unroll
            for (int nt = 0; nt < 8; ++nt) { const bf16x8 bfg = MK8(kl[nt], kh[nt]);
#pragma unroll
                for (int pt = 0; pt < 2; ++pt) acc[pt][nt] = MFMA16(af[pt], bfg, acc[pt][nt]); }
        }
        bf16_t* sp = ST + (((size_t)(b * NCH + cc) * 32 + vh) * 2 + d) * 8192 + (size_t)(16 * pt0 + 4 * quad) * 128 + li;
#pragma unroll
        for (int pt = 0; pt < 2; ++pt)
#pragma unroll
            for (int r = 0; r < 4; ++r) { bf16_t* rp = sp + (16 * pt + r) * 128;
#pragma unroll
                for (int nt = 0; nt < 8; ++nt) rp[16 * nt] = f2bf(acc[pt][nt][r]); }
    }
}

__device__ void phase_scan(const Params& p) {
    bf16_t* ST = (bf16_t*)(p.ws + WS_ST); const float* CT = (const float*)(p.ws + WS_CT);
    constexpr size_t CSTR = (size_t)32 * 2 * 8192;
    for (int v = blockIdx.x * 512 + tid_(); v < NBATCH * 32 * 2 * 1024; v += gridDim.x * 512) {
        const int e8 = v & 1023, chain = v >> 10, b = chain >> 6, vh = (chain >> 1) & 31, d = chain & 1;
        bf16_t* base = ST + (((size_t)b * NCH * 32 + vh) * 2 + d) * 8192 + e8 * 8;
        const float* cbase = CT + ((size_t)b * NCH * 32 + vh) * 2 + d;
        float state[8];
#pragma unroll
        for (int e = 0; e < 8; ++e) state[e] = 0.f;
#pragma unroll 1
        for (int s0 = 0; s0 < NCH; s0 += 6) {
            bf16x8 loc[6]; float dec[6]; int ccs[6];
#pragma unroll
            for (int k = 0; k < 6; ++k) { const int s = s0 + k; const int cc = d == 0 ? (s < 2 ? 64 + s : s - 2) : (s == 0 ? 65 : s == 1 ? 64 : 65 - s);
                ccs[k] = cc; loc[k] = *(const bf16x8*)(base + cc * CSTR); dec[k] = cbase[(size_t)cc * 64]; }
#pragma unroll
            for (int k = 0; k < 6; ++k) { *(bf16x8*)(base + ccs[k] * CSTR) = pack8(state); float lv[8]; unpack8(loc[k], lv); const float dk = __expf(dec[k]);
#pragma unroll
                for (int e = 0; e < 8; ++e) state[e] = state[e] * dk + lv[e]; }
        }
    }
}

template <bool isret>
__device__ void scan_out_item(const Params& p, int l, int item, unsigned char* smem) {
    const bf16_t* T = (const bf16_t*)(p.ws + WS_T); const bf16_t* XBC = (const bf16_t*)(p.ws + WS_XBC); const bf16_t* ST = (const bf16_t*)(p.ws + WS_ST);
    bf16_t* BR = (bf16_t*)(p.ws + WS_BR); float* SSQ = (float*)(p.ws + WS_SSQ);
    const int tid = tid_(), wid = __builtin_amdgcn_readfirstlane(tid >> 6), lane = tid & 63, li = lane & 15, quad = lane >> 4;
    const int ph = item & 1, kind = (item >> 1) & 3, bc = item >> 3, b = bc / NCH, cc = bc % NCH, r0 = b * LT + cc * 128, sub = kind & 1;
    constexpr int XS_STR = 528, QK_STR = 272;
    unsigned char* Xs = smem; unsigned char* Qs = smem + 67584; unsigned char* Ks = smem + 102400; float* arrA = (float*)(smem + 137216); float* arrD = (float*)(smem + 145408);
    const int vw = 4 * ph + (wid >> 1), ih = wid & 1, hsel = 2 * sub + ph;
    __syncthreads();
    for (int q = tid; q < 4096; q += 512) { const int row = q >> 5, c8 = (q & 31) * 8;
        const bf16_t* src = isret ? T + (size_t)(r0 + row) * NTC + C_RV + hsel * 256 + c8 : XBC + (size_t)(r0 + row) * XBCW + hsel * 256 + c8;
        *(bf16x8*)(Xs + row * XS_STR + c8 * 2) = *(const bf16x8*)src; }
    for (int q = tid; q < 2048; q += 512) { const int row = q >> 4, c8 = (q & 15) * 8;
        const bf16_t* sq = isret ? T + (size_t)(r0 + row) * NTC + C_RQ + hsel * 128 + c8 : XBC + (size_t)(r0 + row) * XBCW + 1280 + sub * 128 + c8;
        const bf16_t* sk = isret ? T + (size_t)(r0 + row) * NTC + C_RK + hsel * 128 + c8 : XBC + (size_t)(r0 + row) * XBCW + 1024 + sub * 128 + c8;
        *(bf16x8*)(Qs + row * QK_STR + c8 * 2) = *(const bf16x8*)sq; *(bf16x8*)(Ks + row * QK_STR + c8 * 2) = *(const bf16x8*)sk; }
    float tot0, tot1; scan_prologue(p, l, kind, r0, vw, wid, lane, arrA, arrD, tot0, tot1);
    __syncthreads();
    const int vh = (isret ? 0 : 16) + 8 * sub + vw, vcol = (wid >> 1) * 64;
    const unsigned xsb = (unsigned)(uintptr_t)Xs;
    const int trq = li >> 2, trp = li & 3;
    f32x4 y[4][4];
#pragma unroll
    for (int a = 0; a < 4; ++a)
#pragma unroll
        for (int n = 0; n < 4; ++n) y[a][n] = (f32x4){0.f, 0.f, 0.f, 0.f};
#pragma unroll 1
    for (int d = 0; d < 2; ++d) {
        const float* aa = arrA + (d * 8 + wid) * 128; const float* dd = arrD + (d * 8 + wid) * 128;
        const float aref = aa[64];
        float gj[8][4];
        if constexpr (isret) {
#pragma unroll
            for (int jt = 0; jt < 8; ++jt) { const f32x4 aj = *(const f32x4*)(aa + 16 * jt + 4 * quad);
#pragma unroll
                for (int r = 0; r < 4; ++r) gj[jt][r] = __expf(aref - aj[r]); }
        } else {
#pragma unroll
            for (int jt = 0; jt < 8; ++jt)
#pragma unroll
                for (int r = 0; r < 4; ++r) gj[jt][r] = 0.f;
        }
#pragma unroll
        for (int itl = 0; itl < 4; ++itl) {
            const int i0 = 64 * ih + 16 * itl, ig = i0 + li;
            bf16x8 qf[4];
#pragma unroll
            for (int ks = 0; ks < 4; ++ks) qf[ks] = *(const bf16x8*)(Qs + ig * QK_STR + (32 * ks + 8 * quad) * 2);
            f32x4 st[8];
#pragma unroll
            for (int jt = 0; jt < 8; ++jt) { st[jt] = (f32x4){0.f, 0.f, 0.f, 0.f};
#pragma unroll
                for (int ks = 0; ks < 4; ++ks) { const bf16x8 kf = *(const bf16x8*)(Ks + (16 * jt + li) * QK_STR + (32 * ks + 8 * quad) * 2); st[jt] = MFMA16(kf, qf[ks], st[jt]); } }
            const float ai = aa[ig];
            const float gi = __expf(ai - aref);
            bf16x8 pf[4];
#pragma unroll
            for (int m = 0; m < 4; ++m) { float pv[8];
#pragma unroll
                for (int hf = 0; hf < 2; ++hf) { const int jt = 2 * m + hf, jb = 16 * jt + 4 * quad;
                    if constexpr (isret) {
#pragma unroll
                        for (int r = 0; r < 4; ++r) { const int j = jb + r; const bool valid = d ? (j >= ig) : (j <= ig); pv[hf * 4 + r] = valid ? st[jt][r] * (gi * gj[jt][r]) : 0.f; }
                    } else { const f32x4 aj = *(const f32x4*)(aa + jb), dj = *(const f32x4*)(dd + jb);
#pragma unroll
                        for (int r = 0; r < 4; ++r) { const int j = jb + r; const bool valid = d ? (j >= ig) : (j <= ig); const float e = valid ? __expf(ai - aj[r]) : 0.f; pv[hf * 4 + r] = st[jt][r] * e * dj[r]; } } }
                pf[m] = pack8(pv); }
#pragma unroll
            for (int m = 0; m < 4; ++m) { s16x4 vl[4], vhh[4];
#pragma unroll
                for (int pt = 0; pt < 4; ++pt) { const unsigned ad = xsb + (32 * m + 4 * quad + trq) * XS_STR + (vcol + 16 * pt + 4 * trp) * 2; vl[pt] = tr_rd(ad); vhh[pt] = tr_rd(ad + 16 * XS_STR); }
                LGKM0();
#pragma unroll
                for (int pt = 0; pt < 4; ++pt) y[itl][pt] = MFMA16(pf[m], MK8(vl[pt], vhh[pt]), y[itl][pt]); }
            __builtin_amdgcn_sched_barrier(0);
        }
    }
#pragma unroll 1
    for (int d = 0; d < 2; ++d) {
        const bf16_t* sd = ST + (((size_t)(b * NCH + cc) * 32 + vh) * 2 + d) * 8192;
        f32x4 yi[4][4];
#pragma unroll
        for (int a = 0; a < 4; ++a)
#pragma unroll
            for (int n = 0; n < 4; ++n) yi[a][n] = (f32x4){0.f, 0.f, 0.f, 0.f};
#pragma unroll 1
        for (int ks = 0; ks < 4; ++ks) {
            bf16x8 sf[4];
#pragma unroll
            for (int pt = 0; pt < 4; ++pt) sf[pt] = *(const bf16x8*)(sd + (16 * pt + li) * 128 + 32 * ks + 8 * quad);
#pragma unroll
            for (int itl = 0; itl < 4; ++itl) { const bf16x8 qf = *(const bf16x8*)(Qs + (64 * ih + 16 * itl + li) * QK_STR + (32 * ks + 8 * quad) * 2);
#pragma unroll
                for (int pt = 0; pt < 4; ++pt) yi[itl][pt] = MFMA16(qf, sf[pt], yi[itl][pt]); } }
        const float* aa = arrA + (d * 8 + wid) * 128;
#pragma unroll
        for (int itl = 0; itl < 4; ++itl) { const f32x4 av = *(const f32x4*)(aa + 64 * ih + 16 * itl + 4 * quad);
#pragma unroll
            for (int r = 0; r < 4; ++r) { const float e = __expf(av[r]);
#pragma unroll
                for (int pt = 0; pt < 4; ++pt) y[itl][pt][r] += e * yi[itl][pt][r]; } }
    }
    const float dsk = isret ? 0.f : p.dsk[l * 16 + sub * 8 + vw];
    __syncthreads();
    float* part = arrA; float* tot = arrD;
#pragma unroll
    for (int itl = 0; itl < 4; ++itl) {
#pragma unroll
        for (int r = 0; r < 4; ++r) { const int il = 64 * ih + 16 * itl + 4 * quad + r; float a1 = 0.f, a2 = 0.f;
#pragma unroll
            for (int pt = 0; pt < 4; ++pt) { const int cl = vcol + 16 * pt + li; float yv = y[itl][pt][r];
                if (!isret) { const float xv = bf2f(*(const bf16_t*)(Xs + il * XS_STR + cl * 2)); yv += dsk * xv;
                    const float z = bf2f(T[(size_t)(r0 + il) * NTC + C_SZ + hsel * 256 + cl]); yv *= silu_f(z); y[itl][pt][r] = yv; }
                a1 += yv; a2 += yv * yv; }
#pragma unroll
            for (int o = 1; o < 16; o <<= 1) { a1 += __shfl_xor(a1, o); a2 += __shfl_xor(a2, o); }
            if (li == 0) { part[((wid >> 1) * 128 + il) * 2] = a1; part[((wid >> 1) * 128 + il) * 2 + 1] = a2; } }
        __builtin_amdgcn_sched_barrier(0);
    }
    __syncthreads();
    if (tid < 128) { float t1 = 0.f, t2 = 0.f;
#pragma unroll
        for (int w = 0; w < 4; ++w) { t1 += part[(w * 128 + tid) * 2]; t2 += part[(w * 128 + tid) * 2 + 1]; }
        tot[tid * 2] = t1; tot[tid * 2 + 1] = t2;
        if (!isret) SSQ[(size_t)(r0 + tid) * 4 + sub * 2 + ph] = t2; }
    __syncthreads();
    bf16_t* outp = BR + (size_t)(isret ? 1 : 2) * MROWS * 1024 + hsel * 256;
#pragma unroll
    for (int itl = 0; itl < 4; ++itl)
#pragma unroll
        for (int r = 0; r < 4; ++r) { const int il = 64 * ih + 16 * itl + 4 * quad + r;
            float mu = 0.f, rstd = 1.f;
            if (isret) { const float t1 = tot[il * 2], t2 = tot[il * 2 + 1]; mu = t1 * (1.f / 256.f); const float var = t2 * (1.f / 256.f) - mu * mu; rstd = rsqrtf(fmaxf(var, 0.f) + NEPS); }
#pragma unroll
            for (int pt = 0; pt < 4; ++pt) { const int cl = vcol + 16 * pt + li; float o = (y[itl][pt][r] - mu) * rstd;
                if (isret) { const float gz = bf2f(T[(size_t)(r0 + il) * NTC + C_RG + hsel * 256 + cl]); o *= silu_f(gz); }
                outp[(size_t)(r0 + il) * 1024 + cl] = f2bf(o); } }
}

__device__ void phase_attn_local(const Params& p, int l, unsigned char* smem) {
    const int G = gridDim.x;
    const bf16_t* T = (const bf16_t*)(p.ws + WS_T); const bf16_t* KC = (const bf16_t*)(p.ws + WS_KC); const bf16_t* VC = (const bf16_t*)(p.ws + WS_VC); bf16_t* BR = (bf16_t*)(p.ws + WS_BR);
    const int natt = 512 + (l < DEPTH - 1 ? 16 : 0);
#pragma unroll 1
    for (int rep = 0; rep < REP_AONLY; ++rep)
    for (int a = blockIdx.x; a < natt; a += G) {
        int b, h, rowq, koff, seq;
        if (a < 512) { const int c = a & 255, i = a >> 8, x = c & 7, j = c >> 3, s = i * 8 + x, combo = s >> 2, subh = s & 3; b = combo >> 1; h = (combo & 1) * 4 + subh; rowq = b * LT + j * 256; koff = 0; seq = LT; }
        else { const int a2 = a - 512; b = a2 >> 3; h = a2 & 7; rowq = b * LT + LSEQ; koff = LSEQ; seq = CTXL; }
        const int kvh = h >> 2;
        const size_t kb = ((size_t)(b * 2 + kvh) * LT + koff) * 128;
        att::attn_dense_body<att::bf16>((const att::bf16*)(T + (size_t)rowq * NTC + C_AQ + h * 128), (const att::bf16*)(KC + kb), (const att::bf16*)(VC + kb),
                                        BR + (size_t)rowq * 1024 + h * 128, T + (size_t)rowq * NTC + C_AG + h * 128, seq, (char*)smem);
        __syncthreads();
    }
    for (int it = blockIdx.x; it < NBATCH * NCH * 8; it += G) scan_local_item(p, l, it, smem);
}

__device__ void phase_scan_out(const Params& p, int l, unsigned char* smem) {
    const bool last = (l == DEPTH - 1);
    for (int it = blockIdx.x; it < NBATCH * NCH * 8; it += gridDim.x) { if (last && ((it >> 3) % NCH) >= 64) continue; if (((it >> 1) & 3) < 2) scan_out_item<true>(p, l, it, smem); else scan_out_item<false>(p, l, it, smem); }
}

__global__ void __launch_bounds__(512) mega_fwd(Params p0) {
    extern __shared__ __attribute__((aligned(16))) unsigned char smem[];
    cg::grid_group grid = cg::this_grid();
    const int G = gridDim.x, c = blockIdx.x;
    volatile XLAS unsigned* xst = (volatile XLAS unsigned*)(smem + LDS_BYTES - 16);
    if (threadIdx.x == 0) { xst[0] = 0u; xst[1] = 0u; xst[2] = 0u; xst[3] = 0u; }
    __syncthreads();
    (void)xcd_barrier_post((unsigned*)(p0.ws + WS_BAR), xst);
#define GSYNC() do { XcdBarrier b_; { unsigned char* w_ = p0.ws; asm volatile("" : "+s"(w_)); b_.bar = (unsigned*)(w_ + WS_BAR); } b_.x = xb_xcc_id(); b_.st = (volatile XLAS unsigned*)(smem + LDS_BYTES - 16); xcd_barrier(b_); } while (0)
    phase0(p0, smem); grid.sync();
    phase0b(p0); GSYNC();
    phase0c(p0); GSYNC();
#pragma unroll 1
    for (int l = 0; l < DEPTH; ++l) {
        const bool last = (l == DEPTH - 1);
        Params p = p0; { unsigned char* w_ = p0.ws; asm volatile("" : "+s"(w_)); p.ws = w_; }
        const bf16_t* U = (const bf16_t*)(p.ws + WS_U); bf16_t* T = (bf16_t*)(p.ws + WS_T); bf16_t* BR = (bf16_t*)(p.ws + WS_BR); bf16_t* MG = (bf16_t*)(p.ws + WS_MG);
#pragma unroll 1
        for (int rep = 0; rep < REP_INPROJ; ++rep) {
        { pg8::Gemm g{U, (const bf16_t*)(p.ws + WS_WIN + (size_t)l * SZ_WIN), DM, DM, 0, 0, 0}; pg8::StaticOrder S; S.init(MROWS / 256, NTC / 256, G, c); pg8::EpiT E{T};
          pg8::gemm_phase<pg8::EpiT, pg8::StaticOrder>((PG8_LAS unsigned char*)smem, g, S, E); }
        GSYNC(); }
        phase_prep(p, l); GSYNC();
#pragma unroll 1
        for (int rep = 0; rep < REP_ATTN; ++rep) { phase_attn_local(p, l, smem); GSYNC(); }
        phase_scan(p); GSYNC();
#pragma unroll 1
        for (int rep = 0; rep < REP_SOUT; ++rep) { phase_scan_out(p, l, smem); GSYNC(); }
        { pg8::Gemm g{BR, (const bf16_t*)(p.ws + WS_WBR + (size_t)l * SZ_WBR), 512, 1024, (size_t)MROWS * 1024 * 2, (size_t)DM * 1024 * 2, 1024}; pg8::TileSegOrder S; S.init(last ? 64 : 66, 6, G, c, last ? 1 : 0);
          pg8::EpiGate E{T, MG, (const float*)(p.ws + WS_SSQ)};
          for (int rep = 0; rep < REP_G23; ++rep) { pg8::gemm_phase<pg8::EpiGate, pg8::TileSegOrder>((PG8_LAS unsigned char*)smem, g, S, E); GSYNC(); } }
        { pg8::Gemm g{MG, (const bf16_t*)(p.ws + WS_WOUT + (size_t)l * SZ_WOUT), DM, DM, 0, 0, 0}; pg8::TileSegOrder S; S.init(last ? 64 : 66, 1, G, c, last ? 1 : 0);
          pg8::EpiOut E{(const float*)(p.ws + WS_XR), (const float*)(p.ws + WS_MOD) + (size_t)l * 3 * 6144 + 4096, (float*)(p.ws + WS_T)};
          for (int rep = 0; rep < REP_G23; ++rep) { pg8::gemm_phase<pg8::EpiOut, pg8::TileSegOrder>((PG8_LAS unsigned char*)smem, g, S, E); GSYNC(); } }
        for (int rep = 0; rep < REP_SYNC; ++rep) GSYNC();
        for (int rep = 1; rep < REP_LN; ++rep) { phase_ln(p, l); GSYNC(); }
        phase_ln(p, l);
        if (!last) GSYNC();
    }
}

extern "C" void kernel_launch(void* const* d_in, const int* in_sizes, int n_in, void* d_out, int out_size, void* d_ws, size_t ws_size, hipStream_t stream) {
    static int grid = 0;
    if (grid == 0) {
        if (n_in != 21 || ws_size < WS_END) { fprintf(stderr, "kernel_launch: need 21 inputs and %zu bytes of workspace (got %d, %zu)\n", (size_t)WS_END, n_in, ws_size); grid = -1; return; }
        int dev = 0, cus = 0, per_cu = 0;
        hipGetDevice(&dev); hipDeviceGetAttribute(&cus, hipDeviceAttributeMultiprocessorCount, dev);
        if (hipFuncSetAttribute((const void*)mega_fwd, hipFuncAttributeMaxDynamicSharedMemorySize, LDS_BYTES) != hipSuccess) { fprintf(stderr, "kernel_launch: hipFuncSetAttribute failed\n"); grid = -1; return; }
        if (hipOccupancyMaxActiveBlocksPerMultiprocessor(&per_cu, (const void*)mega_fwd, 512, LDS_BYTES) != hipSuccess || per_cu < 1) { fprintf(stderr, "kernel_launch: occupancy query failed (%d)\n", per_cu); (void)hipGetLastError(); per_cu = 1; }
        grid = cus * per_cu;
    }
    if (grid < 0) return;
    Params p{};
    const float** pp = (const float**)&p;
    for (int i = 0; i < 21; ++i) pp[i] = (const float*)d_in[i];
    p.out = (float*)d_out; p.ws = (unsigned char*)d_ws;
    void* args[] = {&p};
    if (hipMemsetAsync((unsigned char*)d_ws + WS_BAR, 0, XCD_BAR_WORDS * 4, stream) != hipSuccess) { fprintf(stderr, "kernel_launch: hipMemsetAsync failed\n"); return; }
    hipError_t e = hipLaunchCooperativeKernel((const void*)mega_fwd, dim3(grid), dim3(512), args, LDS_BYTES, stream);
    if (e != hipSuccess) fprintf(stderr, "kernel_launch: cooperative launch failed: %s (grid %d)\n", hipGetErrorString(e), grid);
}
```

Before: 11.67 ms.

## Split-K context-row tiles in gate and output GEMMs for load balance

Context tiles in the branch-gate GEMM and the output GEMM are now handled as split-K work units. Their partial results go to fp32 scratch buffers, and a new merge phase (for the gate) or the LayerNorm phase (for the output) reduces them. This is meant to fix the tail imbalance from the two extra 256-row context tiles, which otherwise leave most workgroups idle. The scan-output inner loops also get restructured LDS transposed reads with immediate offsets and batched K-fragment loads, while the new scan_out kernels stay disabled behind macros. The cost is an extra grid sync, more workspace and fp32 traffic for the context rows.

New measurement: 11.31 ms. 3.1% less time.

```diff
diff --git a/kernel.hip b/kernel.hip
--- a/kernel.hip
+++ b/kernel.hip
@@ -25,6 +25,12 @@
 #endif
 #ifndef REP_SOUT
 #define REP_SOUT 1
+#endif
+#ifndef SOUT_RET_NEW
+#define SOUT_RET_NEW 0
+#endif
+#ifndef SOUT_SSM_NEW
+#define SOUT_SSM_NEW 0
 #endif
 #ifndef REP_AONLY
 #define REP_AONLY 1
@@ -61,7 +67,9 @@
 constexpr size_t WS_ROPE = WS_MOD + (size_t)DEPTH * 3 * 6144 * 4;
 constexpr size_t WS_SSQ = WS_ROPE + (size_t)128 * 32 * 2 * 4;
 constexpr size_t WS_BAR = al256(WS_SSQ + (size_t)MROWS * 4 * 4);
-constexpr size_t WS_END = WS_BAR + 16384;
+constexpr size_t WS_MGP = WS_BAR + 16384;
+constexpr size_t WS_VBQ = WS_MGP + (size_t)6 * 512 * DM * 4;
+constexpr size_t WS_END = WS_VBQ + (size_t)4 * 512 * DM * 4;
 
 struct Params {
     const float *x, *c, *ctx, *c_ctx, *ada_w, *ada_b, *w_in, *qn, *kn, *rld, *rgn, *cw, *cb, *dtb, *alog, *dsk, *snw, *wbr, *wout, *lng, *lnb;
@@ -90,7 +98,7 @@
 __device__ __forceinline__ int lds_byte(int r, int c) { const int st = (r >> 4) * 2 + (c >> 5), rr = r & 15, cc = c & 31, ob = rr * 64 + cc * 2; return st * 1024 + (ob ^ (((ob >> 9) & 1) << 5)); }
 __device__ __forceinline__ void stage_rc(int b, int& R, int& C) { const int st = b / 1024, sb = b % 1024, swz = sb ^ (((sb >> 9) & 1) << 5); R = (st >> 1) * 16 + swz / 64; C = (st & 1) * 32 + (swz % 64) / 2; }
 __device__ __forceinline__ int perm32(int rho) { const int n = rho >> 4, i = rho & 15; return 8 * (i >> 2) + 4 * n + (i & 3); }
-struct Unit { int pm, pn, seg; };
+struct Unit { int pm, pn, seg, ctx; };
 struct Gemm { const bf16_t* A; const bf16_t* Bt; int K, ld; size_t segA, segB, half; };
 
 struct StaticOrder {
@@ -100,18 +108,20 @@
         const long L = (long)i * G + c; if (L >= nwg) return false;
         int wgid = (int)L; { const int q = nwg / 8, r = nwg % 8, xcd = wgid % 8, off = wgid / 8; wgid = (xcd < r ? xcd * (q + 1) : r * (q + 1) + (xcd - r) * q) + off; }
         const int nig = 8 * nN, gid = wgid / nig, fm = gid * 8, gsz = (nM - fm) < 8 ? (nM - fm) : 8;
-        u.pm = fm + ((wgid % nig) % gsz); u.pn = (wgid % nig) / gsz; u.seg = 0; return true;
+        u.pm = fm + ((wgid % nig) % gsz); u.pn = (wgid % nig) / gsz; u.seg = 0; u.ctx = 0; return true;
     }
 };
-struct TileSegOrder {
-    int ntiles, nseg, G, c, skipctx;
-    __device__ void init(int nMt, int nseg_, int G_, int c_, int skipctx_) { ntiles = nMt * 8; nseg = nseg_; G = G_; c = c_; skipctx = skipctx_; }
+struct LatCtxOrder {
+    int nseg, G, c, nctx, nl;
+    __device__ void init(int nseg_, int G_, int c_, int nctx_) { nseg = nseg_; G = G_; c = c_; nctx = nctx_; nl = c < 512 ? (512 - c + G - 1) / G : 0; }
     __device__ bool next(int i, Unit& u) const {
-        const int ir = i / nseg; int pm, pn;
-        if (G == 256) { const int x = c & 7, j = c >> 3; pm = ir * 32 + x * 4 + (j >> 3); pn = j & 7; if (pm * 8 >= ntiles) return false; }
-        else { const long t = (long)ir * G + c; if (t >= ntiles) return false; pm = (int)t / 8; pn = (int)t % 8; }
-        if (skipctx && pm >= 32) pm += 1;
-        u.pm = pm; u.pn = pn; u.seg = i % nseg; return true;
+        if (i < nl * nseg) { const int ir = i / nseg; int pm, pn;
+            if (G == 256) { const int x = c & 7, j = c >> 3; pm = ir * 32 + x * 4 + (j >> 3); pn = j & 7; }
+            else { const int t = ir * G + c; pm = t / 8; pn = t % 8; }
+            if (pm >= 32) pm += 1;
+            u.pm = pm; u.pn = pn; u.seg = i % nseg; u.ctx = 0; return true; }
+        const long q = (long)(i - nl * nseg) * G + c; if (q >= nctx) return false;
+        const int t = (int)q / nseg; u.pm = t < 8 ? 32 : 65; u.pn = t & 7; u.seg = (int)q % nseg; u.ctx = 1; return true;
     }
 };
 
@@ -137,11 +147,28 @@
 };
 struct EpiGate {
     static constexpr bool PERM = true;
-    const bf16_t* T; bf16_t* O; const float* SSQ;
+    const bf16_t* T; bf16_t* O; const float* SSQ; float* MGP;
     __device__ __forceinline__ bool operator()(f32x4 (&acc)[2][2][4][2], const Unit& u, int wr, int wc, int fr, int fq) const {
         const int seg = u.seg;
+        const int row0 = u.pm * BM + wr * 64 + fr, col0 = u.pn * BM + wc * 32 + 8 * fq;
+        if (u.ctx) {
+#pragma unroll
+            for (int ai = 0; ai < 2; ++ai)
+#pragma unroll
+                for (int m = 0; m < 4; ++m) { const int row = row0 + ai * HALF + m * 16, crow = (u.pm == 32 ? 0 : 256) + (row - u.pm * BM);
+                    const bf16_t* gp = T + (size_t)row * NTC + C_MG + (seg >> 1) * DM + col0;
+                    const f32x4 sq = *(const f32x4*)(SSQ + (size_t)row * 4);
+                    const float fac = seg < 4 ? 1.f : seg == 4 ? rsqrtf((sq[0] + sq[1]) * (1.f / 512.f) + NEPS) : rsqrtf((sq[2] + sq[3]) * (1.f / 512.f) + NEPS);
+#pragma unroll
+                    for (int bj = 0; bj < 2; ++bj) { float x[8]; unpack8(*(const bf16x8*)(gp + bj * HALF), x);
+                        f32x4 v0 = acc[ai][bj][m][0], v1 = acc[ai][bj][m][1];
+#pragma unroll
+                        for (int e = 0; e < 4; ++e) { v0[e] *= x[e] * fac; v1[e] *= x[4 + e] * fac; }
+                        float* op = MGP + ((size_t)seg * 512 + crow) * DM + col0 + bj * HALF;
+                        *(f32x4*)op = v0; *(f32x4*)(op + 4) = v1; } }
+            return true;
+        }
         if (seg == 0 || seg == 2) return false;
-        const int row0 = u.pm * BM + wr * 64 + fr, col0 = u.pn * BM + wc * 32 + 8 * fq;
 #pragma unroll
         for (int ai = 0; ai < 2; ++ai)
 #pragma unroll
@@ -176,9 +203,22 @@
 };
 struct EpiOut {
     static constexpr bool PERM = false;
-    const float* XR; const float* gate; float* V;
+    const float* XR; const float* gate; float* V; float* VBQ;
     __device__ __forceinline__ bool operator()(f32x4 (&acc)[2][2][4][2], const Unit& u, int wr, int wc, int fr, int fq) const {
         const int row0 = u.pm * BM + wr * 64 + fr, col0 = u.pn * BM + wc * 32 + 4 * fq;
+        if (u.ctx) {
+#pragma unroll
+            for (int ai = 0; ai < 2; ++ai)
+#pragma unroll
+                for (int m = 0; m < 4; ++m) { const int row = row0 + ai * HALF + m * 16, crow = (u.pm == 32 ? 0 : 256) + (row - u.pm * BM);
+                    float* op = VBQ + ((size_t)u.seg * 512 + crow) * DM + col0;
+#pragma unroll
+                    for (int bj = 0; bj < 2; ++bj)
+#pragma unroll
+                        for (int n = 0; n < 2; ++n) *(f32x4*)(op + bj * HALF + n * 16) = acc[ai][bj][m][n]; }
+            return true;
+        }
+        if (u.seg < 3) return false;
         const int set = (u.pm % 33 == 32) ? 2 : u.pm / 33;
         const float* gp = gate + set * 6144 + col0;
         f32x4 gv[2][2];
@@ -517,6 +557,7 @@
 
 
 __device__ __forceinline__ s16x4 tr_rd(unsigned addr) { s16x4 r; asm volatile("ds_read_b64_tr_b16 %0, %1" : "=&v"(r) : "v"(addr) : "memory"); return r; }
+template <int OFF> __device__ __forceinline__ s16x4 tr_rdo(unsigned addr) { s16x4 r; asm volatile("ds_read_b64_tr_b16 %0, %1 offset:%2" : "=&v"(r) : "v"(addr), "i"(OFF) : "memory"); return r; }
 #define LGKM0() do { asm volatile("s_waitcnt lgkmcnt(0)" ::: "memory"); __builtin_amdgcn_sched_barrier(0); } while (0)
 #define MK8(L, H) (bf16x8){L[0], L[1], L[2], L[3], H[0], H[1], H[2], H[3]}
 #define MFMA16(a, b, c) __builtin_amdgcn_mfma_f32_16x16x32_bf16(a, b, c, 0, 0, 0)
@@ -640,8 +681,16 @@
         const int b = r / LT, t = r % LT;
         if (last && t >= LSEQ) continue;
         f32x4 v[8]; float s = 0.f;
+        if (t >= LSEQ) {
+            const float* VBQ = (const float*)(p.ws + WS_VBQ) + (size_t)(b * CTXL + (t - LSEQ)) * DM; const float* gc = MOD + ((size_t)(l * 3) + 2) * 6144 + 4096;
+#pragma unroll
+            for (int i = 0; i < 8; ++i) { const int col = (i * 64 + lane) * 4;
+                const f32x4 q = (*(const f32x4*)(VBQ + col) + *(const f32x4*)(VBQ + (size_t)512 * DM + col)) + (*(const f32x4*)(VBQ + (size_t)1024 * DM + col) + *(const f32x4*)(VBQ + (size_t)1536 * DM + col));
+                v[i] = *(const f32x4*)(XR + (size_t)r * DM + col) * DN_ALPHA + *(const f32x4*)(gc + col) * q; s += (v[i][0] + v[i][1]) + (v[i][2] + v[i][3]); }
+        } else {
 #pragma unroll
         for (int i = 0; i < 8; ++i) { v[i] = *(const f32x4*)(VB + (size_t)r * DM + (i * 64 + lane) * 4); s += (v[i][0] + v[i][1]) + (v[i][2] + v[i][3]); }
+        }
         const float mu = wave_sum(s) * (1.f / DM); float q = 0.f;
 #pragma unroll
         for (int i = 0; i < 8; ++i) { const f32x4 d = v[i] - mu; q += (d[0] * d[0] + d[1] * d[1]) + (d[2] * d[2] + d[3] * d[3]); }
@@ -654,6 +703,20 @@
             else { *(f32x4*)(XR + (size_t)r * DM + col) = y;
                 const f32x4 u = y * (*(const f32x4*)(md + 2048 + col) + 1.f) + *(const f32x4*)(md + col);
                 u32x2 w; w.x = cvt_pk(u[0], u[1]); w.y = cvt_pk(u[2], u[3]); *(u32x2*)(U + (size_t)r * DM + col) = w; } }
+    }
+}
+
+__device__ void phase_mgconv(const Params& p) {
+    const float* MGP = (const float*)(p.ws + WS_MGP); bf16_t* MG = (bf16_t*)(p.ws + WS_MG);
+    for (int e8 = blockIdx.x * 512 + tid_(); e8 < 512 * 256; e8 += gridDim.x * 512) {
+        const int row = e8 >> 8, c8 = (e8 & 255) * 8; float sacc[8];
+#pragma unroll
+        for (int e = 0; e < 8; ++e) sacc[e] = 0.f;
+#pragma unroll
+        for (int q = 0; q < 6; ++q) { const float* sp = MGP + ((size_t)q * 512 + row) * DM + c8; const f32x4 a = *(const f32x4*)sp, bq = *(const f32x4*)(sp + 4);
+            sacc[0] += a[0]; sacc[1] += a[1]; sacc[2] += a[2]; sacc[3] += a[3]; sacc[4] += bq[0]; sacc[5] += bq[1]; sacc[6] += bq[2]; sacc[7] += bq[3]; }
+        const int grow = row < 256 ? LSEQ + row : LT + LSEQ + (row - 256);
+        *(bf16x8*)(MG + (size_t)grow * DM + c8) = pack8(sacc);
     }
 }
 
@@ -822,6 +885,177 @@
     }
 }
 
+__device__ __forceinline__ void scan_out_stage(const Params& p, bool isret, int r0, int sub, int hsel, int tid, unsigned char* Xs, unsigned char* Qs, unsigned char* Ks) {
+    const bf16_t* T = (const bf16_t*)(p.ws + WS_T); const bf16_t* XBC = (const bf16_t*)(p.ws + WS_XBC);
+    constexpr int XS_STR = 528, QK_STR = 272;
+    for (int q = tid; q < 4096; q += 512) { const int row = q >> 5, c8 = (q & 31) * 8;
+        const bf16_t* src = isret ? T + (size_t)(r0 + row) * NTC + C_RV + hsel * 256 + c8 : XBC + (size_t)(r0 + row) * XBCW + hsel * 256 + c8;
+        *(bf16x8*)(Xs + row * XS_STR + c8 * 2) = *(const bf16x8*)src; }
+    for (int q = tid; q < 2048; q += 512) { const int row = q >> 4, c8 = (q & 15) * 8;
+        const bf16_t* sq = isret ? T + (size_t)(r0 + row) * NTC + C_RQ + hsel * 128 + c8 : XBC + (size_t)(r0 + row) * XBCW + 1280 + sub * 128 + c8;
+        const bf16_t* sk = isret ? T + (size_t)(r0 + row) * NTC + C_RK + hsel * 128 + c8 : XBC + (size_t)(r0 + row) * XBCW + 1024 + sub * 128 + c8;
+        *(bf16x8*)(Qs + row * QK_STR + c8 * 2) = *(const bf16x8*)sq; *(bf16x8*)(Ks + row * QK_STR + c8 * 2) = *(const bf16x8*)sk; }
+}
+#define SOUT_ST(qf, st, i0) do { _Pragma("unroll") for (int ks = 0; ks < 4; ++ks) qf[ks] = *(const bf16x8*)(Qs + ((i0) + li) * QK_STR + (32 * ks + 8 * quad) * 2); \
+    _Pragma("unroll") for (int jt = 0; jt < 8; ++jt) { st[jt] = (f32x4){0.f, 0.f, 0.f, 0.f}; \
+        _Pragma("unroll") for (int ks = 0; ks < 4; ++ks) { const bf16x8 kf = *(const bf16x8*)(Ks + (16 * jt + li) * QK_STR + (32 * ks + 8 * quad) * 2); st[jt] = MFMA16(kf, qf[ks], st[jt]); } } } while (0)
+#define SOUT_P(pf, st, aa, dd, d, ig) do { const float ai_ = (aa)[ig]; _Pragma("unroll") for (int m = 0; m < 4; ++m) { float pv[8]; \
+    _Pragma("unroll") for (int hf = 0; hf < 2; ++hf) { const int jt = 2 * m + hf, jb = 16 * jt + 4 * quad; const f32x4 aj = *(const f32x4*)((aa) + jb), dj = *(const f32x4*)((dd) + jb); \
+        _Pragma("unroll") for (int r = 0; r < 4; ++r) { const int j = jb + r; const bool valid = (d) ? (j >= (ig)) : (j <= (ig)); const float e = valid ? __expf(ai_ - aj[r]) : 0.f; pv[hf * 4 + r] = st[jt][r] * e * dj[r]; } } \
+    pf[m] = pack8(pv); } } while (0)
+
+__device__ void scan_out_ret(const Params& p, int l, int item, unsigned char* smem) {
+    const bf16_t* T = (const bf16_t*)(p.ws + WS_T); const bf16_t* ST = (const bf16_t*)(p.ws + WS_ST); bf16_t* BR = (bf16_t*)(p.ws + WS_BR);
+    const int tid = tid_(), wid = __builtin_amdgcn_readfirstlane(tid >> 6), lane = tid & 63, li = lane & 15, quad = lane >> 4;
+    const int ph = item & 1, kind = (item >> 1) & 3, bc = item >> 3, b = bc / NCH, cc = bc % NCH, r0 = b * LT + cc * 128, sub = kind & 1, hsel = 2 * sub + ph;
+    constexpr int XS_STR = 528, QK_STR = 272;
+    unsigned char* Xs = smem; unsigned char* Qs = smem + 67584; unsigned char* Ks = smem + 102400; float* arrA = (float*)(smem + 137216); float* arrD = (float*)(smem + 145408);
+    __syncthreads();
+    scan_out_stage(p, true, r0, sub, hsel, tid, Xs, Qs, Ks);
+    float tot0, tot1; scan_prologue(p, l, kind, r0, 4 * ph, wid, lane, arrA, arrD, tot0, tot1);
+    __syncthreads();
+    const unsigned xsb = (unsigned)(uintptr_t)Xs;
+    const int trq = li >> 2, trp = li & 3, i0 = 16 * wid, ig = i0 + li;
+    f32x4 y[16];
+#pragma unroll
+    for (int n = 0; n < 16; ++n) y[n] = (f32x4){0.f, 0.f, 0.f, 0.f};
+    bf16x8 qf[4];
+    {
+        f32x4 st[8];
+        SOUT_ST(qf, st, i0);
+#pragma unroll 1
+        for (int d = 0; d < 2; ++d) {
+            const float* aa = arrA + (d * 8 + wid) * 128; const float* dd = arrD + (d * 8 + wid) * 128;
+            bf16x8 pf[4];
+            SOUT_P(pf, st, aa, dd, d, ig);
+#pragma unroll
+            for (int m = 0; m < 4; ++m)
+#pragma unroll
+                for (int pb = 0; pb < 4; ++pb) { s16x4 vl[4], vhh[4];
+#pragma unroll
+                    for (int pt = 0; pt < 4; ++pt) { const unsigned ad = xsb + (32 * m + 4 * quad + trq) * XS_STR + (64 * pb + 16 * pt + 4 * trp) * 2; vl[pt] = tr_rd(ad); vhh[pt] = tr_rd(ad + 16 * XS_STR); }
+                    LGKM0();
+#pragma unroll
+                    for (int pt = 0; pt < 4; ++pt) y[4 * pb + pt] = MFMA16(pf[m], MK8(vl[pt], vhh[pt]), y[4 * pb + pt]); }
+        }
+    }
+#pragma unroll 1
+    for (int d = 0; d < 2; ++d) {
+        const bf16_t* sd = ST + (((size_t)(b * NCH + cc) * 32 + 8 * sub + 4 * ph) * 2 + d) * 8192;
+        f32x4 yi[16];
+#pragma unroll
+        for (int n = 0; n < 16; ++n) yi[n] = (f32x4){0.f, 0.f, 0.f, 0.f};
+#pragma unroll
+        for (int ks = 0; ks < 4; ++ks) {
+#pragma unroll
+            for (int pt = 0; pt < 16; ++pt) { const bf16x8 sf = *(const bf16x8*)(sd + (size_t)(pt >> 2) * 16384 + (16 * (pt & 3) + li) * 128 + 32 * ks + 8 * quad); yi[pt] = MFMA16(qf[ks], sf, yi[pt]); }
+            __builtin_amdgcn_sched_barrier(0);
+        }
+        const f32x4 av = *(const f32x4*)(arrA + (d * 8 + wid) * 128 + i0 + 4 * quad);
+#pragma unroll
+        for (int r = 0; r < 4; ++r) { const float e = __expf(av[r]);
+#pragma unroll
+            for (int pt = 0; pt < 16; ++pt) y[pt][r] += e * yi[pt][r]; }
+    }
+    bf16_t* outp = BR + (size_t)MROWS * 1024 + hsel * 256;
+#pragma unroll
+    for (int r = 0; r < 4; ++r) { const int il = i0 + 4 * quad + r; float a1 = 0.f, a2 = 0.f;
+#pragma unroll
+        for (int pt = 0; pt < 16; ++pt) { a1 += y[pt][r]; a2 += y[pt][r] * y[pt][r]; }
+#pragma unroll
+        for (int o = 1; o < 16; o <<= 1) { a1 += __shfl_xor(a1, o); a2 += __shfl_xor(a2, o); }
+        const float mu = a1 * (1.f / 256.f), var = a2 * (1.f / 256.f) - mu * mu, rstd = rsqrtf(fmaxf(var, 0.f) + NEPS);
+#pragma unroll
+        for (int pt = 0; pt < 16; ++pt) { const int cl = 16 * pt + li; const float gz = bf2f(T[(size_t)(r0 + il) * NTC + C_RG + hsel * 256 + cl]);
+            outp[(size_t)(r0 + il) * 1024 + cl] = f2bf((y[pt][r] - mu) * rstd * silu_f(gz)); } }
+}
+
+__device__ void scan_out_ssm(const Params& p, int l, int item, unsigned char* smem) {
+    const bf16_t* T = (const bf16_t*)(p.ws + WS_T); const bf16_t* ST = (const bf16_t*)(p.ws + WS_ST); bf16_t* BR = (bf16_t*)(p.ws + WS_BR); float* SSQ = (float*)(p.ws + WS_SSQ);
+    const int tid = tid_(), wid = __builtin_amdgcn_readfirstlane(tid >> 6), lane = tid & 63, li = lane & 15, quad = lane >> 4;
+    const int ph = item & 1, kind = (item >> 1) & 3, bc = item >> 3, b = bc / NCH, cc = bc % NCH, r0 = b * LT + cc * 128, sub = kind & 1, hsel = 2 * sub + ph;
+    constexpr int XS_STR = 528, QK_STR = 272;
+    unsigned char* Xs = smem; unsigned char* Qs = smem + 67584; unsigned char* Ks = smem + 102400; float* arrA = (float*)(smem + 137216); float* arrD = (float*)(smem + 145408);
+    const int vw = 4 * ph + (wid >> 1), ih = wid & 1;
+    __syncthreads();
+    scan_out_stage(p, false, r0, sub, hsel, tid, Xs, Qs, Ks);
+    float tot0, tot1; scan_prologue(p, l, kind, r0, vw, wid, lane, arrA, arrD, tot0, tot1);
+    __syncthreads();
+    const int vh = 16 + 8 * sub + vw, vcol = (wid >> 1) * 64;
+    const unsigned xsb = (unsigned)(uintptr_t)Xs;
+    const int trq = li >> 2, trp = li & 3;
+    f32x4 y[4][4];
+#pragma unroll
+    for (int a = 0; a < 4; ++a)
+#pragma unroll
+        for (int n = 0; n < 4; ++n) y[a][n] = (f32x4){0.f, 0.f, 0.f, 0.f};
+#pragma unroll
+    for (int itl = 0; itl < 4; ++itl) {
+        const int i0 = 64 * ih + 16 * itl, ig = i0 + li;
+        bf16x8 qf[4]; f32x4 st[8];
+        SOUT_ST(qf, st, i0);
+#pragma unroll 1
+        for (int d = 0; d < 2; ++d) {
+            const float* aa = arrA + (d * 8 + wid) * 128; const float* dd = arrD + (d * 8 + wid) * 128;
+            bf16x8 pf[4];
+            SOUT_P(pf, st, aa, dd, d, ig);
+#pragma unroll
+            for (int m = 0; m < 4; ++m) { s16x4 vl[4], vhh[4];
+#pragma unroll
+                for (int pt = 0; pt < 4; ++pt) { const unsigned ad = xsb + (32 * m + 4 * quad + trq) * XS_STR + (vcol + 16 * pt + 4 * trp) * 2; vl[pt] = tr_rd(ad); vhh[pt] = tr_rd(ad + 16 * XS_STR); }
+                LGKM0();
+#pragma unroll
+                for (int pt = 0; pt < 4; ++pt) y[itl][pt] = MFMA16(pf[m], MK8(vl[pt], vhh[pt]), y[itl][pt]); }
+        }
+        __builtin_amdgcn_sched_barrier(0);
+    }
+#pragma unroll 1
+    for (int d = 0; d < 2; ++d) {
+        const bf16_t* sd = ST + (((size_t)(b * NCH + cc) * 32 + vh) * 2 + d) * 8192;
+        f32x4 yi[4][4];
+#pragma unroll
+        for (int a = 0; a < 4; ++a)
+#pragma unroll
+            for (int n = 0; n < 4; ++n) yi[a][n] = (f32x4){0.f, 0.f, 0.f, 0.f};
+#pragma unroll 1
+        for (int ks = 0; ks < 4; ++ks) {
+            bf16x8 sf[4];
+#pragma unroll
+            for (int pt = 0; pt < 4; ++pt) sf[pt] = *(const bf16x8*)(sd + (16 * pt + li) * 128 + 32 * ks + 8 * quad);
+#pragma unroll
+            for (int itl = 0; itl < 4; ++itl) { const bf16x8 qf = *(const bf16x8*)(Qs + (64 * ih + 16 * itl + li) * QK_STR + (32 * ks + 8 * quad) * 2);
+#pragma unroll
+                for (int pt = 0; pt < 4; ++pt) yi[itl][pt] = MFMA16(qf, sf[pt], yi[itl][pt]); } }
+        const float* aa = arrA + (d * 8 + wid) * 128;
+#pragma unroll
+        for (int itl = 0; itl < 4; ++itl) { const f32x4 av = *(const f32x4*)(aa + 64 * ih + 16 * itl + 4 * quad);
+#pragma unroll
+            for (int r = 0; r < 4; ++r) { const float e = __expf(av[r]);
+#pragma unroll
+                for (int pt = 0; pt < 4; ++pt) y[itl][pt][r] += e * yi[itl][pt][r]; } }
+    }
+    const float dsk = p.dsk[l * 16 + sub * 8 + vw];
+    __syncthreads();
+    float* part = arrA;
+    bf16_t* outp = BR + (size_t)2 * MROWS * 1024 + hsel * 256;
+#pragma unroll
+    for (int itl = 0; itl < 4; ++itl) {
+#pragma unroll
+        for (int r = 0; r < 4; ++r) { const int il = 64 * ih + 16 * itl + 4 * quad + r; float a2 = 0.f;
+#pragma unroll
+            for (int pt = 0; pt < 4; ++pt) { const int cl = vcol + 16 * pt + li;
+                const float xv = bf2f(*(const bf16_t*)(Xs + il * XS_STR + cl * 2)); const float z = bf2f(T[(size_t)(r0 + il) * NTC + C_SZ + hsel * 256 + cl]);
+                const float yv = (y[itl][pt][r] + dsk * xv) * silu_f(z); a2 += yv * yv;
+                outp[(size_t)(r0 + il) * 1024 + cl] = f2bf(yv); }
+#pragma unroll
+            for (int o = 1; o < 16; o <<= 1) a2 += __shfl_xor(a2, o);
+            if (li == 0) part[(wid >> 1) * 128 + il] = a2; }
+        __builtin_amdgcn_sched_barrier(0);
+    }
+    __syncthreads();
+    if (tid < 128) SSQ[(size_t)(r0 + tid) * 4 + sub * 2 + ph] = (part[tid] + part[128 + tid]) + (part[256 + tid] + part[384 + tid]);
+}
+
 template <bool isret>
 __device__ void scan_out_item(const Params& p, int l, int item, unsigned char* smem) {
     const bf16_t* T = (const bf16_t*)(p.ws + WS_T); const bf16_t* XBC = (const bf16_t*)(p.ws + WS_XBC); const bf16_t* ST = (const bf16_t*)(p.ws + WS_ST);
@@ -844,6 +1078,7 @@
     const int vh = (isret ? 0 : 16) + 8 * sub + vw, vcol = (wid >> 1) * 64;
     const unsigned xsb = (unsigned)(uintptr_t)Xs;
     const int trq = li >> 2, trp = li & 3;
+    const unsigned trb = xsb + (4 * quad + trq) * XS_STR + (vcol + 4 * trp) * 2;
     f32x4 y[4][4];
 #pragma unroll
     for (int a = 0; a < 4; ++a)
@@ -852,6 +1087,7 @@
 #pragma unroll 1
     for (int d = 0; d < 2; ++d) {
         const float* aa = arrA + (d * 8 + wid) * 128; const float* dd = arrD + (d * 8 + wid) * 128;
+        int sgn = d ? -1 : 1; asm volatile("" : "+v"(sgn));
         const float aref = aa[64];
         float gj[8][4];
         if constexpr (isret) {
@@ -873,9 +1109,13 @@
             for (int ks = 0; ks < 4; ++ks) qf[ks] = *(const bf16x8*)(Qs + ig * QK_STR + (32 * ks + 8 * quad) * 2);
             f32x4 st[8];
 #pragma unroll
-            for (int jt = 0; jt < 8; ++jt) { st[jt] = (f32x4){0.f, 0.f, 0.f, 0.f};
-#pragma unroll
-                for (int ks = 0; ks < 4; ++ks) { const bf16x8 kf = *(const bf16x8*)(Ks + (16 * jt + li) * QK_STR + (32 * ks + 8 * quad) * 2); st[jt] = MFMA16(kf, qf[ks], st[jt]); } }
+            for (int jt = 0; jt < 8; ++jt) st[jt] = (f32x4){0.f, 0.f, 0.f, 0.f};
+#pragma unroll
+            for (int ks = 0; ks < 4; ++ks) { bf16x8 kf[8];
+#pragma unroll
+                for (int jt = 0; jt < 8; ++jt) kf[jt] = *(const bf16x8*)(Ks + (16 * jt + li) * QK_STR + (32 * ks + 8 * quad) * 2);
+#pragma unroll
+                for (int jt = 0; jt < 8; ++jt) st[jt] = MFMA16(kf[jt], qf[ks], st[jt]); }
             const float ai = aa[ig];
             const float gi = __expf(ai - aref);
             bf16x8 pf[4];
@@ -885,18 +1125,18 @@
                 for (int hf = 0; hf < 2; ++hf) { const int jt = 2 * m + hf, jb = 16 * jt + 4 * quad;
                     if constexpr (isret) {
 #pragma unroll
-                        for (int r = 0; r < 4; ++r) { const int j = jb + r; const bool valid = d ? (j >= ig) : (j <= ig); pv[hf * 4 + r] = valid ? st[jt][r] * (gi * gj[jt][r]) : 0.f; }
+                        for (int r = 0; r < 4; ++r) { const int j = jb + r; const bool valid = (j - ig) * sgn <= 0; pv[hf * 4 + r] = valid ? st[jt][r] * (gi * gj[jt][r]) : 0.f; }
                     } else { const f32x4 aj = *(const f32x4*)(aa + jb), dj = *(const f32x4*)(dd + jb);
 #pragma unroll
-                        for (int r = 0; r < 4; ++r) { const int j = jb + r; const bool valid = d ? (j >= ig) : (j <= ig); const float e = valid ? __expf(ai - aj[r]) : 0.f; pv[hf * 4 + r] = st[jt][r] * e * dj[r]; } } }
+                        for (int r = 0; r < 4; ++r) { const int j = jb + r; const bool valid = (j - ig) * sgn <= 0; const float e = valid ? __expf(ai - aj[r]) : 0.f; pv[hf * 4 + r] = st[jt][r] * e * dj[r]; } } }
                 pf[m] = pack8(pv); }
-#pragma unroll
-            for (int m = 0; m < 4; ++m) { s16x4 vl[4], vhh[4];
-#pragma unroll
-                for (int pt = 0; pt < 4; ++pt) { const unsigned ad = xsb + (32 * m + 4 * quad + trq) * XS_STR + (vcol + 16 * pt + 4 * trp) * 2; vl[pt] = tr_rd(ad); vhh[pt] = tr_rd(ad + 16 * XS_STR); }
-                LGKM0();
-#pragma unroll
-                for (int pt = 0; pt < 4; ++pt) y[itl][pt] = MFMA16(pf[m], MK8(vl[pt], vhh[pt]), y[itl][pt]); }
+#define SO_PV(m) do { s16x4 vl[4], vhh[4]; \
+                vl[0] = tr_rdo<(32 * (m)) * 528 + 0>(trb); vhh[0] = tr_rdo<(32 * (m) + 16) * 528 + 0>(trb); vl[1] = tr_rdo<(32 * (m)) * 528 + 32>(trb); vhh[1] = tr_rdo<(32 * (m) + 16) * 528 + 32>(trb); \
+                vl[2] = tr_rdo<(32 * (m)) * 528 + 64>(trb); vhh[2] = tr_rdo<(32 * (m) + 16) * 528 + 64>(trb); vl[3] = tr_rdo<(32 * (m)) * 528 + 96>(trb); vhh[3] = tr_rdo<(32 * (m) + 16) * 528 + 96>(trb); \
+                LGKM0(); \
+                _Pragma("unroll") for (int pt = 0; pt < 4; ++pt) y[itl][pt] = MFMA16(pf[m], MK8(vl[pt], vhh[pt]), y[itl][pt]); } while (0)
+            SO_PV(0); SO_PV(1); SO_PV(2); SO_PV(3);
+#undef SO_PV
             __builtin_amdgcn_sched_barrier(0);
         }
     }
@@ -909,14 +1149,18 @@
 #pragma unroll
             for (int n = 0; n < 4; ++n) yi[a][n] = (f32x4){0.f, 0.f, 0.f, 0.f};
 #pragma unroll 1
-        for (int ks = 0; ks < 4; ++ks) {
-            bf16x8 sf[4];
-#pragma unroll
-            for (int pt = 0; pt < 4; ++pt) sf[pt] = *(const bf16x8*)(sd + (16 * pt + li) * 128 + 32 * ks + 8 * quad);
-#pragma unroll
-            for (int itl = 0; itl < 4; ++itl) { const bf16x8 qf = *(const bf16x8*)(Qs + (64 * ih + 16 * itl + li) * QK_STR + (32 * ks + 8 * quad) * 2);
-#pragma unroll
-                for (int pt = 0; pt < 4; ++pt) yi[itl][pt] = MFMA16(qf, sf[pt], yi[itl][pt]); } }
+        for (int kh = 0; kh < 2; ++kh) {
+        bf16x8 sf[2][4];
+#pragma unroll
+        for (int k2 = 0; k2 < 2; ++k2)
+#pragma unroll
+            for (int pt = 0; pt < 4; ++pt) sf[k2][pt] = *(const bf16x8*)(sd + (16 * pt + li) * 128 + 32 * (2 * kh + k2) + 8 * quad);
+#pragma unroll
+        for (int k2 = 0; k2 < 2; ++k2) {
+#pragma unroll
+            for (int itl = 0; itl < 4; ++itl) { const bf16x8 qf = *(const bf16x8*)(Qs + (64 * ih + 16 * itl + li) * QK_STR + (32 * (2 * kh + k2) + 8 * quad) * 2);
+#pragma unroll
+                for (int pt = 0; pt < 4; ++pt) yi[itl][pt] = MFMA16(qf, sf[k2][pt], yi[itl][pt]); } } }
         const float* aa = arrA + (d * 8 + wid) * 128;
 #pragma unroll
         for (int itl = 0; itl < 4; ++itl) { const f32x4 av = *(const f32x4*)(aa + 64 * ih + 16 * itl + 4 * quad);
@@ -983,7 +1227,7 @@
 
 __device__ void phase_scan_out(const Params& p, int l, unsigned char* smem) {
     const bool last = (l == DEPTH - 1);
-    for (int it = blockIdx.x; it < NBATCH * NCH * 8; it += gridDim.x) { if (last && ((it >> 3) % NCH) >= 64) continue; if (((it >> 1) & 3) < 2) scan_out_item<true>(p, l, it, smem); else scan_out_item<false>(p, l, it, smem); }
+    for (int it = blockIdx.x; it < NBATCH * NCH * 8; it += gridDim.x) { if (last && ((it >> 3) % NCH) >= 64) continue; if (((it >> 1) & 3) < 2) { if (SOUT_RET_NEW) scan_out_ret(p, l, it, smem); else scan_out_item<true>(p, l, it, smem); } else { if (SOUT_SSM_NEW) scan_out_ssm(p, l, it, smem); else scan_out_item<false>(p, l, it, smem); } }
 }
 
 __global__ void __launch_bounds__(512) mega_fwd(Params p0) {
@@ -1014,12 +1258,15 @@
         phase_scan(p); GSYNC();
 #pragma unroll 1
         for (int rep = 0; rep < REP_SOUT; ++rep) { phase_scan_out(p, l, smem); GSYNC(); }
-        { pg8::Gemm g{BR, (const bf16_t*)(p.ws + WS_WBR + (size_t)l * SZ_WBR), 512, 1024, (size_t)MROWS * 1024 * 2, (size_t)DM * 1024 * 2, 1024}; pg8::TileSegOrder S; S.init(last ? 64 : 66, 6, G, c, last ? 1 : 0);
-          pg8::EpiGate E{T, MG, (const float*)(p.ws + WS_SSQ)};
-          for (int rep = 0; rep < REP_G23; ++rep) { pg8::gemm_phase<pg8::EpiGate, pg8::TileSegOrder>((PG8_LAS unsigned char*)smem, g, S, E); GSYNC(); } }
-        { pg8::Gemm g{MG, (const bf16_t*)(p.ws + WS_WOUT + (size_t)l * SZ_WOUT), DM, DM, 0, 0, 0}; pg8::TileSegOrder S; S.init(last ? 64 : 66, 1, G, c, last ? 1 : 0);
-          pg8::EpiOut E{(const float*)(p.ws + WS_XR), (const float*)(p.ws + WS_MOD) + (size_t)l * 3 * 6144 + 4096, (float*)(p.ws + WS_T)};
-          for (int rep = 0; rep < REP_G23; ++rep) { pg8::gemm_phase<pg8::EpiOut, pg8::TileSegOrder>((PG8_LAS unsigned char*)smem, g, S, E); GSYNC(); } }
+        { pg8::Gemm g{BR, (const bf16_t*)(p.ws + WS_WBR + (size_t)l * SZ_WBR), 512, 1024, (size_t)MROWS * 1024 * 2, (size_t)DM * 1024 * 2, 1024}; pg8::LatCtxOrder S; S.init(6, G, c, last ? 0 : 96);
+          pg8::EpiGate E{T, MG, (const float*)(p.ws + WS_SSQ), (float*)(p.ws + WS_MGP)};
+          pg8::gemm_phase<pg8::EpiGate, pg8::LatCtxOrder>((PG8_LAS unsigned char*)smem, g, S, E); }
+        GSYNC();
+        if (!last) { phase_mgconv(p); GSYNC(); }
+        { pg8::Gemm g{MG, (const bf16_t*)(p.ws + WS_WOUT + (size_t)l * SZ_WOUT), 512, DM, 2048, 2048, 1024}; pg8::LatCtxOrder S; S.init(4, G, c, last ? 0 : 64);
+          pg8::EpiOut E{(const float*)(p.ws + WS_XR), (const float*)(p.ws + WS_MOD) + (size_t)l * 3 * 6144 + 4096, (float*)(p.ws + WS_T), (float*)(p.ws + WS_VBQ)};
+          pg8::gemm_phase<pg8::EpiOut, pg8::LatCtxOrder>((PG8_LAS unsigned char*)smem, g, S, E); }
+        GSYNC();
         for (int rep = 0; rep < REP_SYNC; ++rep) GSYNC();
         for (int rep = 1; rep < REP_LN; ++rep) { phase_ln(p, l); GSYNC(); }
         phase_ln(p, l);
```
